# Kernel tuning notes

Measured on AMD Instinct MI355X. Metric: run time of the kernel, lower is better.

Reference implementation:

```python
"""One layer of a bidirectional hybrid encoder trunk (Hymba-style parallel head groups).

Layer (pre-RMSNorm, plain residual adds):
  x = x + 1/2 * SwiGLU_1(RMSNorm(x))                      macaron half-step FFN
  h = RMSNorm(x); P = h @ w_in                             single combined input projection
      P[:, :, :1536]  -> Hyena group   (v, x1, x2; 512 channels = 8 channel groups of 64)
      P[:, :, 1536:]  -> attention group (q, k, v; 8 heads x 64)
  y_hy = x2 * (H2 * (x1 * (H1 * v)))                       order-2 Hyena, bidirectional long convs
  y_at = mixture of dilated sliding-window attentions with ALiBi, merged by softmax denominators
  x = x + concat(RMSNorm(y_hy), RMSNorm(y_at)) @ w_out     single output projection
  x = x + 1/2 * SwiGLU_2(RMSNorm(x))                      macaron half-step FFN
  out = RMSNorm(x)
Input x: (BATCH, SEQ, D_MODEL) float32. Output: (BATCH, SEQ, D_MODEL).
"""
import math
import jax, jax.numpy as jnp
from jax import lax
import numpy as np

D_MODEL = 1024
BATCH = 8
SEQ = 2048
DEPTH = 1

D_MIX = D_MODEL
D_HYENA = D_MIX // 2
D_ATTN = D_MIX - D_HYENA
HEAD_DIM = 64
N_HEADS = D_ATTN // HEAD_DIM
HYENA_ORDER = 2
SHORT_CONV = 3
FILTER_EMB = 33
FILTER_BANDS = (FILTER_EMB - 1) // 2
FILTER_WIDTH = 64
N_DIRS = 2
DECAY_TARGET = 1e-2
FAST_DECAY_PCT = 0.3
SLOW_DECAY_PCT = 1.5
DILATED_PATTERNS = ((128, 1), (512, 4), (2048, 16))
D_FF = 2816
RMS_EPS = 1e-6
NEG_INF = -1e30


def rmsnorm(x, g):
    xf = x.astype(jnp.float32)
    y = xf * lax.rsqrt(jnp.mean(xf * xf, axis=-1, keepdims=True) + RMS_EPS)
    return (y * g.astype(jnp.float32)).astype(x.dtype)


def swiglu(h, w_gate, w_up, w_down):
    return (jax.nn.silu(h @ w_gate) * (h @ w_up)) @ w_down


def alibi_slopes():
    return jnp.asarray(np.array([2.0 ** (-8.0 * (i + 1) / N_HEADS) for i in range(N_HEADS)], np.float32))


def short_conv(u, w, b):
    L = u.shape[1]
    r = SHORT_CONV // 2
    up = jnp.pad(u, ((0, 0), (r, r), (0, 0)))
    y = b
    for i in range(SHORT_CONV):
        y = y + up[:, i:i + L] * w[i]
    return y


def hyena_filters(L, fw1, fb1, fw2, fb2, fw3, fb3, fw_out, f_freq):
    t = jnp.linspace(0.0, 1.0, L, dtype=jnp.float32)[:, None]
    w = 2.0 * math.pi * jnp.arange(L, dtype=jnp.float32)[:, None] / L
    f = jnp.linspace(1e-4, FILTER_BANDS - 1, FILTER_BANDS, dtype=jnp.float32)[None, :]
    z = jnp.concatenate([t, jnp.cos(f * w), -jnp.sin(f * w)], axis=-1)
    freq = f_freq.astype(jnp.float32)
    h = jnp.sin(freq * (z @ fw1.astype(jnp.float32) + fb1.astype(jnp.float32)))
    h = jnp.sin(freq * (h @ fw2.astype(jnp.float32) + fb2.astype(jnp.float32)))
    h = jnp.sin(freq * (h @ fw3.astype(jnp.float32) + fb3.astype(jnp.float32)))
    k = (h @ fw_out.astype(jnp.float32)).reshape(L, HYENA_ORDER, N_DIRS, D_HYENA)
    max_decay = math.log(DECAY_TARGET) / FAST_DECAY_PCT
    min_decay = math.log(DECAY_TARGET) / SLOW_DECAY_PCT
    deltas = jnp.linspace(min_decay, max_decay, D_HYENA, dtype=jnp.float32)
    decay = jnp.exp(-t * jnp.abs(deltas)[None, :])
    return k * decay[:, None, None, :]


def bidir_long_conv(u, h_fwd, h_bwd, skip):
    L = u.shape[1]
    h_full = jnp.concatenate([h_fwd, jnp.zeros_like(h_fwd[:1]), h_bwd[:0:-1]], axis=0)
    Hf = jnp.fft.rfft(h_full, axis=0)
    U = jnp.fft.rfft(u, n=2 * L, axis=1)
    y = jnp.fft.irfft(U * Hf[None], n=2 * L, axis=1)[:, :L]
    return y + u * skip


def hyena_mixer(u3, conv_w, conv_b, fw1, fb1, fw2, fb2, fw3, fb3, fw_out, f_freq, f_skip):
    L = u3.shape[1]
    u = short_conv(u3.astype(jnp.float32), conv_w.astype(jnp.float32), conv_b.astype(jnp.float32))
    v, x1, x2 = jnp.split(u, 3, axis=-1)
    filt = hyena_filters(L, fw1, fb1, fw2, fb2, fw3, fb3, fw_out, f_freq)
    skip = f_skip.astype(jnp.float32)
    z = v
    for o, gate in enumerate((x1, x2)):
        z = gate * bidir_long_conv(z, filt[:, o, 0], filt[:, o, 1], skip[o])
    return z


def dilated_window_attention(q, k, v, window, dilation, slopes):
    B, S, H, Dh = q.shape
    R = window // (2 * dilation)
    Lsub = S // dilation
    nblk = -(-Lsub // R)
    Lp = nblk * R

    def to_sub(a):
        return a.reshape(B, Lsub, dilation, H, Dh).transpose(0, 2, 3, 1, 4)

    qs, ks, vs = to_sub(q), to_sub(k), to_sub(v)
    qs = jnp.pad(qs, ((0, 0), (0, 0), (0, 0), (0, Lp - Lsub), (0, 0)))
    pad_kv = ((0, 0), (0, 0), (0, 0), (R, Lp - Lsub + R), (0, 0))
    ks, vs = jnp.pad(ks, pad_kv), jnp.pad(vs, pad_kv)
    qb = qs.reshape(B, dilation, H, nblk, R, Dh)

    def band(a):
        ab = a.reshape(B, dilation, H, nblk + 2, R, Dh)
        return jnp.concatenate([ab[:, :, :, :nblk], ab[:, :, :, 1:nblk + 1], ab[:, :, :, 2:]], axis=4)

    kb, vb = band(ks), band(vs)
    scores = jnp.einsum('bdhnqc,bdhnkc->bdhnqk', qb, kb) / math.sqrt(Dh)
    qi = jnp.arange(nblk)[:, None, None] * R + jnp.arange(R)[None, :, None]
    kj = jnp.arange(nblk)[:, None, None] * R + jnp.arange(3 * R)[None, None, :] - R
    rel = kj - qi
    valid = (jnp.abs(rel) <= R) & (kj >= 0) & (kj < Lsub)
    alibi = -slopes[:, None, None, None] * (dilation * jnp.abs(rel)).astype(jnp.float32)[None]
    scores = jnp.where(valid, scores + alibi[None, None], NEG_INF)
    m = jnp.max(scores, axis=-1, keepdims=True)
    p = jnp.exp(scores - m)
    den = jnp.sum(p, axis=-1, keepdims=True)
    out = jnp.einsum('bdhnqk,bdhnkc->bdhnqc', p, vb) / den
    lse = (m + jnp.log(den))[..., 0]
    out = out.reshape(B, dilation, H, Lp, Dh)[:, :, :, :Lsub].transpose(0, 3, 1, 2, 4).reshape(B, S, H, Dh)
    lse = lse.reshape(B, dilation, H, Lp)[..., :Lsub].transpose(0, 3, 1, 2).reshape(B, S, H)
    return out, lse


def dilated_attention_mixer(a3):
    B, S, _ = a3.shape
    a3 = a3.astype(jnp.float32)
    q, k, v = [t.reshape(B, S, N_HEADS, HEAD_DIM) for t in jnp.split(a3, 3, axis=-1)]
    slopes = alibi_slopes()
    outs, lses = [], []
    for window, dilation in DILATED_PATTERNS:
        o, l = dilated_window_attention(q, k, v, window, dilation, slopes)
        outs.append(o)
        lses.append(l)
    wts = jax.nn.softmax(jnp.stack(lses, axis=0), axis=0)
    out = jnp.sum(wts[..., None] * jnp.stack(outs, axis=0), axis=0)
    return out.reshape(B, S, D_ATTN)


def setup_inputs(seed: int = 0) -> dict:
    key = jax.random.key(seed)
    ks = jax.random.split(key, 32)
    f32 = jnp.float32
    nrm = lambda k, shape, s: jax.random.normal(k, shape, f32) * s
    gain = lambda k, n: 1.0 + 0.02 * jax.random.normal(k, (n,), f32)
    D, F = D_MODEL, D_FF
    return {
        "x": jax.random.normal(ks[0], (BATCH, SEQ, D), f32),
        "ffn1_norm_g": gain(ks[1], D),
        "ffn1_w_gate": nrm(ks[2], (D, F), D ** -0.5),
        "ffn1_w_up": nrm(ks[3], (D, F), D ** -0.5),
        "ffn1_w_down": nrm(ks[4], (F, D), F ** -0.5),
        "mix_norm_g": gain(ks[5], D),
        "w_in": nrm(ks[6], (D, 3 * D_HYENA + 3 * D_ATTN), D ** -0.5),
        "hy_conv_w": nrm(ks[7], (SHORT_CONV, 3 * D_HYENA), SHORT_CONV ** -0.5),
        "hy_conv_b": nrm(ks[8], (3 * D_HYENA,), 0.02),
        "hy_filt_w1": nrm(ks[9], (FILTER_EMB, FILTER_WIDTH), FILTER_EMB ** -0.5),
        "hy_filt_b1": nrm(ks[10], (FILTER_WIDTH,), 0.1),
        "hy_filt_w2": nrm(ks[11], (FILTER_WIDTH, FILTER_WIDTH), FILTER_WIDTH ** -0.5),
        "hy_filt_b2": nrm(ks[12], (FILTER_WIDTH,), 0.1),
        "hy_filt_w3": nrm(ks[13], (FILTER_WIDTH, FILTER_WIDTH), FILTER_WIDTH ** -0.5),
        "hy_filt_b3": nrm(ks[14], (FILTER_WIDTH,), 0.1),
        "hy_filt_w_out": nrm(ks[15], (FILTER_WIDTH, HYENA_ORDER * N_DIRS * D_HYENA), 0.1 * FILTER_WIDTH ** -0.5),
        "hy_filt_freq": 1.0 + 0.1 * jax.random.normal(ks[16], (FILTER_WIDTH,), f32),
        "hy_filt_skip": nrm(ks[17], (HYENA_ORDER, D_HYENA), 0.5),
        "hy_out_norm_g": gain(ks[18], D_HYENA),
        "attn_out_norm_g": gain(ks[19], D_ATTN),
        "w_out": nrm(ks[20], (D_MIX, D), D_MIX ** -0.5),
        "ffn2_norm_g": gain(ks[21], D),
        "ffn2_w_gate": nrm(ks[22], (D, F), D ** -0.5),
        "ffn2_w_up": nrm(ks[23], (D, F), D ** -0.5),
        "ffn2_w_down": nrm(ks[24], (F, D), F ** -0.5),
        "final_norm_g": gain(ks[25], D),
    }


def reference(x, ffn1_norm_g, ffn1_w_gate, ffn1_w_up, ffn1_w_down, mix_norm_g, w_in,
              hy_conv_w, hy_conv_b, hy_filt_w1, hy_filt_b1, hy_filt_w2, hy_filt_b2,
              hy_filt_w3, hy_filt_b3, hy_filt_w_out, hy_filt_freq, hy_filt_skip,
              hy_out_norm_g, attn_out_norm_g, w_out, ffn2_norm_g, ffn2_w_gate, ffn2_w_up,
              ffn2_w_down, final_norm_g):
    for _ in range(DEPTH):
        x = x + 0.5 * swiglu(rmsnorm(x, ffn1_norm_g), ffn1_w_gate, ffn1_w_up, ffn1_w_down)
        h = rmsnorm(x, mix_norm_g)
        proj = h @ w_in
        y_hy = hyena_mixer(proj[..., :3 * D_HYENA], hy_conv_w, hy_conv_b,
                           hy_filt_w1, hy_filt_b1, hy_filt_w2, hy_filt_b2,
                           hy_filt_w3, hy_filt_b3, hy_filt_w_out, hy_filt_freq, hy_filt_skip)
        y_at = dilated_attention_mixer(proj[..., 3 * D_HYENA:])
        y = jnp.concatenate([rmsnorm(y_hy, hy_out_norm_g), rmsnorm(y_at, attn_out_norm_g)], axis=-1)
        x = x + (y.astype(x.dtype) @ w_out)
        x = x + 0.5 * swiglu(rmsnorm(x, ffn2_norm_g), ffn2_w_gate, ffn2_w_up, ffn2_w_down)
    return rmsnorm(x, final_norm_g)
```

## Files before the change

kernel.hip:

```cpp
#include <hip/hip_runtime.h>
#include <hip/hip_cooperative_groups.h>
#include <cstdio>
#include <cstdint>
namespace cg = cooperative_groups;
namespace pg8 {
#define PG8_LAS __attribute__((address_space(3)))
typedef unsigned short bf16_t;
typedef short bf16x8 __attribute__((ext_vector_type(8)));
typedef float f32x4 __attribute__((ext_vector_type(4)));
typedef unsigned u32x4 __attribute__((ext_vector_type(4)));
constexpr int BM = 256, BK = 64, HALF = 128, HTB = HALF * BK * 2  , STAGE_BYTES = 8 * HTB, NXCD = 8, WGM = 8;

__host__ __device__ __forceinline__ int lds_byte(int r, int c) { const int st = (r >> 4) * 2 + (c >> 5), rr = r & 15, cc = c & 31, ob = rr * 64 + cc * 2; return st * 1024 + (ob ^ (((ob >> 9) & 1) << 5)); }
__host__ __device__ __forceinline__ void stage_rc(int b, int& R, int& C) { const int st = b / 1024, sb = b % 1024, swz = sb ^ (((sb >> 9) & 1) << 5); R = (st >> 1) * 16 + swz / 64; C = (st & 1) * 32 + (swz % 64) / 2; }
__host__ __device__ __forceinline__ int perm32(int rho) { const int n = rho >> 4, i = rho & 15; return 8 * (i >> 2) + 4 * n + (i & 3); }

struct Unit { int pm, pn, z; };
struct Gemm { const bf16_t* A; const bf16_t* Bt; int M, N, K; const bf16_t* A2; const bf16_t* Bt2; };

struct StaticOrder {
    int nM, nN, nwg, G, c;
    __host__ __device__ void init(int M, int N, int G_, int c_) { nM = M / BM; nN = N / BM; nwg = nM * nN; G = G_; c = c_; }
    __host__ __device__ bool next(int i, Unit& u) const {
        const long L = (long)i * G + c; if (L >= nwg) return false;
        int wgid = (int)L; { const int q = nwg / NXCD, r = nwg % NXCD, xcd = wgid % NXCD, off = wgid / NXCD; wgid = (xcd < r ? xcd * (q + 1) : r * (q + 1) + (xcd - r) * q) + off; }
        const int nig = WGM * nN, gid = wgid / nig, fm = gid * WGM, gsz = (nM - fm) < WGM ? (nM - fm) : WGM;
        u.pm = fm + ((wgid % nig) % gsz); u.pn = (wgid % nig) / gsz; u.z = 0; return true;
    }
    __device__ __forceinline__ void a_ready(const Unit&) const {}
    __device__ __forceinline__ void done(const Unit&) const {}
};

__device__ __forceinline__ unsigned cvt_pk_bf16(float lo, float hi) { unsigned r; asm volatile("v_cvt_pk_bf16_f32 %0, %1, %2" : "=v"(r) : "v"(lo), "v"(hi)); return r; }
typedef float f32x2 __attribute__((ext_vector_type(2)));
__device__ __forceinline__ f32x2 gelu_pk(f32x2 v) {
    const f32x2 av = __builtin_elementwise_abs(v), d = av * 0.2316418882f + 1.0f;
    f32x2 t; t.x = __builtin_amdgcn_rcpf(d.x); t.y = __builtin_amdgcn_rcpf(d.y);
    f32x2 q = t * 0.5307027145f + (-0.7265760135f); q = q * t + 0.7107068705f; q = q * t + (-0.142248368f); q = q * t + 0.127414796f; q = q * t;
    const f32x2 s = (v * v) * (-0.72134752044f);
    f32x2 e; e.x = __builtin_amdgcn_exp2f(s.x); e.y = __builtin_amdgcn_exp2f(s.y);
    const f32x2 m = v * (q * e), r = v - m;
    f32x2 o; o.x = v.x < 0.f ? m.x : r.x; o.y = v.y < 0.f ? m.y : r.y; return o;
}

struct EpiSwiglu {
    static constexpr bool PERM = true, AFTER_DRAIN = false;
    bf16_t* H; int ldh;
    __device__ __forceinline__ void operator()(const f32x4 (&acc)[2][2][4][2], const Unit& u, int wr, int wc, int fr, int fq) const {
        const int row0 = u.pm * BM + wr * 64 + fr, col0 = u.pn * HALF + wc * 32 + 8 * fq;
#pragma unroll
        for (int ai = 0; ai < 2; ++ai)
#pragma unroll
            for (int m = 0; m < 4; ++m) { bf16_t* rowp = H + (size_t)(row0 + ai * HALF + m * 16) * ldh + col0;
                float o[8];
#pragma unroll
                for (int n = 0; n < 2; ++n)
#pragma unroll
                    for (int e = 0; e < 4; ++e) { const float g = acc[ai][0][m][n][e], up = acc[ai][1][m][n][e];
                        const float sg = g * __builtin_amdgcn_rcpf(1.0f + __builtin_amdgcn_exp2f(-1.4426950408889634f * g)); o[n * 4 + e] = sg * up; }
                u32x4 w; w.x = cvt_pk_bf16(o[0], o[1]); w.y = cvt_pk_bf16(o[2], o[3]); w.z = cvt_pk_bf16(o[4], o[5]); w.w = cvt_pk_bf16(o[6], o[7]);
                *(u32x4*)rowp = w; }
    }
};
struct EpiResid {
    static constexpr bool PERM = false, AFTER_DRAIN = false;
    const float* base; float* out; int ldc; float scale;
    __device__ __forceinline__ void operator()(const f32x4 (&acc)[2][2][4][2], const Unit& u, int wr, int wc, int fr, int fq) const {
        const int row0 = u.pm * BM + wr * 64 + fr, col0 = u.pn * BM + wc * 32 + 4 * fq;
#pragma unroll
        for (int ai = 0; ai < 2; ++ai)
#pragma unroll
            for (int m = 0; m < 4; ++m) { const size_t off = (size_t)(row0 + ai * HALF + m * 16) * ldc + col0;
#pragma unroll
                for (int bj = 0; bj < 2; ++bj)
#pragma unroll
                    for (int n = 0; n < 2; ++n) { const f32x4 bs = *(const f32x4*)(base + off + bj * HALF + n * 16);
                        *(f32x4*)(out + off + bj * HALF + n * 16) = bs + acc[ai][bj][m][n] * scale; } }
    }
};
struct EpiStore2 {
    static constexpr bool PERM = true, AFTER_DRAIN = false;
    bf16_t* O0; int ld0; bf16_t* O1; int ld1;
    __device__ __forceinline__ void operator()(const f32x4 (&acc)[2][2][4][2], const Unit& u, int wr, int wc, int fr, int fq) const {
        bf16_t* O = u.z ? O1 : O0; const int ldc = u.z ? ld1 : ld0;
        const int row0 = u.pm * BM + wr * 64 + fr, col0 = u.pn * BM + wc * 32 + 8 * fq;
#pragma unroll
        for (int ai = 0; ai < 2; ++ai)
#pragma unroll
            for (int m = 0; m < 4; ++m) { bf16_t* rowp = O + (size_t)(row0 + ai * HALF + m * 16) * ldc + col0;
#pragma unroll
                for (int bj = 0; bj < 2; ++bj) { const f32x4 v0 = acc[ai][bj][m][0], v1 = acc[ai][bj][m][1];
                    u32x4 w; w.x = cvt_pk_bf16(v0[0], v0[1]); w.y = cvt_pk_bf16(v0[2], v0[3]); w.z = cvt_pk_bf16(v1[0], v1[1]); w.w = cvt_pk_bf16(v1[2], v1[3]);
                    *(u32x4*)(rowp + bj * HALF) = w; } }
    }
};
struct WinOrder {
    StaticOrder so;
    __host__ __device__ void init(int G_, int c_) { so.init(64 * BM, 12 * BM, G_, c_); }
    __host__ __device__ bool next(int i, Unit& u) const {
        Unit v; if (!so.next(i, v)) return false;
        if (v.pn < 6) { u.pm = v.pn; u.pn = v.pm; u.z = 0; } else { u.pm = v.pm; u.pn = v.pn - 6; u.z = 1; }
        return true;
    }
    __device__ __forceinline__ void a_ready(const Unit&) const {}
    __device__ __forceinline__ void done(const Unit&) const {}
};
template <class Epi, class Sched, bool ALIGN_EPI = false, bool SP2 = false>
__device__ __forceinline__ void gemm_phase(PG8_LAS unsigned char* lds, const Gemm g, const Sched& S, const Epi& E) {
    int tid_ = threadIdx.x; asm volatile("" : "+v"(tid_));
    const int tid = tid_, wid = __builtin_amdgcn_readfirstlane(tid >> 6), lane = tid & 63, wr = wid >> 2, wc = wid & 3, fr = lane & 15, fq = lane >> 4;
    const int K = g.K, nt = K / BK;
    unsigned voffA[2], voffB[2];
#pragma unroll
    for (int i = 0; i < 2; ++i) { int R, C; stage_rc(tid * 16 + i * 8192, R, C); const int Rb = Epi::PERM ? ((R & ~31) + perm32(R & 31)) : R;
        voffA[i] = (unsigned)(R * K + C) * 2u; voffB[i] = (unsigned)(Rb * K + C) * 2u; }
    const size_t kstep = (size_t)(BK * 2);
    const size_t hstep = (size_t)HALF * K * 2;
    const size_t tstep = 2 * hstep;
    const unsigned ldsw = (unsigned)wid * 1024u;
    const int aoff = lds_byte(wr * 64 + fr, fq * 8), boff = lds_byte(wc * 32 + fr, fq * 8);
#define PG8_SA(b, h) (((b) * 2 + (h)) * HTB)
#define PG8_SB(b, h) ((4 + (b) * 2 + (h)) * HTB)
#define PG8_STAGE(bufoff, gbase, voff) do { _Pragma("unroll") for (int _i = 0; _i < 2; ++_i) \
        __builtin_amdgcn_global_load_lds((const unsigned*)((const char*)(gbase) + (voff)[_i]), (PG8_LAS unsigned*)(lds + (bufoff) + ldsw + _i * 8192), 16, 0, 0); } while (0)
#define PG8_LDA(dst, b, h) do { _Pragma("unroll") for (int m = 0; m < 4; ++m) _Pragma("unroll") for (int k = 0; k < 2; ++k) dst[m][k] = *(const PG8_LAS bf16x8*)(lds + PG8_SA(b, h) + aoff + m * 2048 + k * 1024); } while (0)
#define PG8_LDB(dst, b, h) do { _Pragma("unroll") for (int n = 0; n < 2; ++n) _Pragma("unroll") for (int k = 0; k < 2; ++k) dst[n][k] = *(const PG8_LAS bf16x8*)(lds + PG8_SB(b, h) + boff + n * 2048 + k * 1024); } while (0)
#define PG8_MMA(ai, bj, At, Bt) do { __builtin_amdgcn_s_setprio(1); _Pragma("unroll") for (int m = 0; m < 4; ++m) _Pragma("unroll") for (int n = 0; n < 2; ++n) _Pragma("unroll") for (int k = 0; k < 2; ++k) \
        acc[ai][bj][m][n] = __builtin_amdgcn_mfma_f32_16x16x32_bf16(Bt[n][k], At[m][k], acc[ai][bj][m][n], 0, 0, 0); __builtin_amdgcn_s_setprio(0); } while (0)
#define PG8_WAIT_V(n) asm volatile("s_waitcnt vmcnt(" #n ")" ::: "memory")
#define PG8_WAIT_L(n) asm volatile("s_waitcnt lgkmcnt(" #n ")" ::: "memory")
#define PG8_BAR __builtin_amdgcn_s_barrier()
#define PG8_SCHED __builtin_amdgcn_sched_barrier(0)
    Unit cur, nxt; int ui = 0;
    if (!S.next(0, cur)) return;
    f32x4 acc[2][2][4][2];
#pragma unroll
    for (int a = 0; a < 2; ++a)
#pragma unroll
        for (int b = 0; b < 2; ++b)
#pragma unroll
            for (int m = 0; m < 4; ++m)
#pragma unroll
                for (int n = 0; n < 2; ++n) acc[a][b][m][n] = (f32x4){0.f, 0.f, 0.f, 0.f};
    bf16x8 At[4][2], B0[2][2], B1[2][2];
    const char* cA = (const char*)(cur.z ? g.A2 : g.A) + (size_t)cur.pm * tstep; const char* cB = (const char*)(cur.z ? g.Bt2 : g.Bt) + (size_t)cur.pn * tstep;
    S.a_ready(cur);
    if constexpr (SP2) {
        PG8_STAGE(PG8_SB(0, 0), cB, voffB); PG8_STAGE(PG8_SB(0, 1), cB + hstep, voffB); PG8_STAGE(PG8_SA(0, 0), cA, voffA); PG8_STAGE(PG8_SA(0, 1), cA + hstep, voffA);
        if (wr == 1) PG8_BAR;
        PG8_WAIT_V(2); PG8_BAR;
        PG8_STAGE(PG8_SB(1, 0), cB + kstep, voffB); PG8_STAGE(PG8_SA(1, 0), cA + kstep, voffA); PG8_STAGE(PG8_SB(1, 1), cB + hstep + kstep, voffB);
        PG8_WAIT_V(6); PG8_BAR;
    } else {
        PG8_STAGE(PG8_SB(0, 0), cB, voffB); PG8_STAGE(PG8_SA(0, 0), cA, voffA); PG8_STAGE(PG8_SB(0, 1), cB + hstep, voffB); PG8_STAGE(PG8_SA(0, 1), cA + hstep, voffA);
        if (wr == 1) PG8_BAR;
        PG8_WAIT_V(4); PG8_BAR;
        PG8_STAGE(PG8_SB(1, 0), cB + kstep, voffB); PG8_STAGE(PG8_SA(1, 0), cA + kstep, voffA); PG8_STAGE(PG8_SB(1, 1), cB + hstep + kstep, voffB);
        PG8_WAIT_V(6); PG8_BAR;
    }
    for (;;) {
        const bool has_next = S.next(ui + 1, nxt);
        const char* nA = has_next ? (const char*)(nxt.z ? g.A2 : g.A) + (size_t)nxt.pm * tstep : cA; const char* nB = has_next ? (const char*)(nxt.z ? g.Bt2 : g.Bt) + (size_t)nxt.pn * tstep : cB;
        for (int t = 0; t < nt; t += 2) {
            const bool last = (t == nt - 2);
            const char* a1 = cA + (size_t)(t + 1) * kstep;
            const char* a2 = last ? nA : cA + (size_t)(t + 2) * kstep; const char* b2 = last ? nB : cB + (size_t)(t + 2) * kstep;
            const char* a3 = a2 + kstep; const char* b3 = b2 + kstep;
            if (last && has_next) S.a_ready(nxt);
            if constexpr (SP2) {
            PG8_LDB(B0, 0, 0); PG8_LDB(B1, 0, 1); PG8_SCHED; PG8_LDA(At, 0, 0); PG8_STAGE(PG8_SA(1, 1), a1 + hstep, voffA);
            PG8_WAIT_V(8); PG8_WAIT_L(0); PG8_BAR; PG8_MMA(0, 0, At, B0); PG8_MMA(0, 1, At, B1); PG8_BAR; PG8_SCHED;
            PG8_LDA(At, 0, 1); PG8_STAGE(PG8_SB(0, 0), b2, voffB); PG8_STAGE(PG8_SB(0, 1), b2 + hstep, voffB); PG8_STAGE(PG8_SA(0, 0), a2, voffA);
            PG8_WAIT_V(8); PG8_WAIT_L(0); PG8_BAR; PG8_MMA(1, 0, At, B0); PG8_MMA(1, 1, At, B1); PG8_BAR; PG8_SCHED;
            PG8_LDB(B0, 1, 0); PG8_LDB(B1, 1, 1); PG8_SCHED; PG8_LDA(At, 1, 0); PG8_STAGE(PG8_SA(0, 1), a2 + hstep, voffA);
            PG8_WAIT_V(8); PG8_WAIT_L(0); PG8_BAR; PG8_MMA(0, 0, At, B0); PG8_MMA(0, 1, At, B1); PG8_BAR; PG8_SCHED;
            PG8_LDA(At, 1, 1); PG8_STAGE(PG8_SB(1, 0), b3, voffB); PG8_STAGE(PG8_SB(1, 1), b3 + hstep, voffB); PG8_STAGE(PG8_SA(1, 0), a3, voffA);
            PG8_WAIT_V(8); PG8_WAIT_L(0); PG8_BAR; PG8_MMA(1, 0, At, B0); PG8_MMA(1, 1, At, B1); PG8_BAR; PG8_SCHED;
            } else {
            PG8_LDB(B0, 0, 0); PG8_SCHED; PG8_LDA(At, 0, 0); PG8_STAGE(PG8_SA(1, 1), a1 + hstep, voffA);
            PG8_WAIT_L(8); PG8_BAR; PG8_WAIT_L(0); PG8_MMA(0, 0, At, B0); PG8_BAR; PG8_SCHED;
            PG8_LDB(B1, 0, 1); PG8_STAGE(PG8_SB(0, 0), b2, voffB);
            PG8_BAR; PG8_WAIT_L(0); PG8_MMA(0, 1, At, B1); PG8_BAR;
            PG8_LDA(At, 0, 1); PG8_STAGE(PG8_SA(0, 0), a2, voffA);
            PG8_BAR; PG8_WAIT_L(0); PG8_MMA(1, 0, At, B0); PG8_BAR; PG8_SCHED;
            PG8_STAGE(PG8_SB(0, 1), b2 + hstep, voffB);
            PG8_WAIT_V(6); PG8_BAR; PG8_MMA(1, 1, At, B1); PG8_BAR;
            PG8_LDB(B0, 1, 0); PG8_SCHED; PG8_LDA(At, 1, 0); PG8_STAGE(PG8_SA(0, 1), a2 + hstep, voffA);
            PG8_WAIT_L(8); PG8_BAR; PG8_WAIT_L(0); PG8_MMA(0, 0, At, B0); PG8_BAR; PG8_SCHED;
            PG8_LDB(B1, 1, 1); PG8_STAGE(PG8_SB(1, 0), b3, voffB);
            PG8_BAR; PG8_WAIT_L(0); PG8_MMA(0, 1, At, B1); PG8_BAR;
            PG8_LDA(At, 1, 1); PG8_STAGE(PG8_SA(1, 0), a3, voffA);
            PG8_BAR; PG8_WAIT_L(0); PG8_MMA(1, 0, At, B0); PG8_BAR; PG8_SCHED;
            PG8_STAGE(PG8_SB(1, 1), b3 + hstep, voffB);
            PG8_WAIT_V(6); PG8_BAR; PG8_MMA(1, 1, At, B1); PG8_BAR;
            }
        }
        if constexpr (ALIGN_EPI) { if (wr == 0) PG8_BAR; }
        if constexpr (!Epi::AFTER_DRAIN) { E(acc, cur, wr, wc, fr, fq); S.done(cur); }
        if (!has_next) break;
#pragma unroll
        for (int a = 0; a < 2; ++a)
#pragma unroll
            for (int b = 0; b < 2; ++b)
#pragma unroll
                for (int m = 0; m < 4; ++m)
#pragma unroll
                    for (int n = 0; n < 2; ++n) acc[a][b][m][n] = (f32x4){0.f, 0.f, 0.f, 0.f};
        cur = nxt; cA = nA; cB = nB; ++ui;
        if constexpr (ALIGN_EPI) { if (wr == 1) PG8_BAR; }
    }
    PG8_WAIT_V(0);
    if constexpr (!ALIGN_EPI) { if (wr == 0) PG8_BAR; }
    PG8_BAR;
    if constexpr (Epi::AFTER_DRAIN) { E.fused(acc, cur, wr, wc, fr, fq, lds, wid, lane); S.done(cur); }
#undef PG8_SA
#undef PG8_SB
#undef PG8_STAGE
#undef PG8_LDA
#undef PG8_LDB
#undef PG8_MMA
#undef PG8_WAIT_V
#undef PG8_WAIT_L
#undef PG8_BAR
#undef PG8_SCHED
}
}
constexpr int NWAVES = 8;
constexpr int M = 16384, D = 1024, FF = 2816, NBATCH = 8, SEQ = 2048, DH = 512, NQKV = 1536;
constexpr float RMS_EPS = 1e-6f;
constexpr int LDS_BYTES = 147456;
constexpr size_t MiB = 1u << 20;
constexpr size_t WS_W1A = 0, WS_W1D = 11 * MiB, WS_WIN = 17 * MiB, WS_WOUT = 23 * MiB, WS_W2A = 25 * MiB, WS_W2D = 36 * MiB;
constexpr size_t WS_XN = 42 * MiB;
constexpr size_t WS_H = 74 * MiB;
constexpr size_t WS_PT = 74 * MiB;
constexpr size_t WS_QKV = 122 * MiB;
constexpr size_t WS_YHT = 170 * MiB;
constexpr size_t WS_YA = 186 * MiB;
constexpr size_t WS_Y = 202 * MiB;
constexpr size_t WS_G = 234 * MiB;
constexpr size_t WS_H3 = 242 * MiB;
constexpr size_t WS_BAR = 243 * MiB;
constexpr size_t WS_END = 244 * MiB;

#define LAS __attribute__((address_space(3)))
typedef unsigned short bf16;
typedef float f32x4 __attribute__((ext_vector_type(4)));
typedef unsigned u32x4 __attribute__((ext_vector_type(4)));
typedef unsigned u32x2 __attribute__((ext_vector_type(2)));
typedef short bf16x8 __attribute__((ext_vector_type(8)));
typedef short s16x4 __attribute__((ext_vector_type(4)));
#define LDS_WAIT() asm volatile("s_waitcnt lgkmcnt(0)" ::: "memory")
using pg8::cvt_pk_bf16;
__device__ __forceinline__ float bf2f(unsigned v) { return __uint_as_float(v << 16); }
__device__ __forceinline__ unsigned f2bf(float f) { return cvt_pk_bf16(f, 0.f) & 0xffffu; }
__device__ __forceinline__ float wave_sum(float v) {
#pragma unroll
    for (int o = 1; o < 64; o <<= 1) v += __shfl_xor(v, o);
    return v;
}

struct Params { const float* in[26]; float* out; unsigned char* ws; };
enum { I_X = 0, I_G1, I_WG1, I_WU1, I_WD1, I_GMIX, I_WIN, I_CW, I_CB, I_FW1, I_FB1, I_FW2, I_FB2, I_FW3, I_FB3, I_FWO, I_FREQ, I_SKIP, I_GHY, I_GAT, I_WOUT, I_G2, I_WG2, I_WU2, I_WD2, I_GFIN };

__device__ __forceinline__ void p0_transpose_item(const float* W, int K, int N, bf16* WT, int k0, int n0, int drow0, LAS float* scr, int lane) {
#pragma unroll 8
    for (int i = 0; i < 32; ++i) { const int kk = 2 * i + (lane >> 5); scr[kk * 33 + (lane & 31)] = W[(size_t)(k0 + kk) * N + n0 + (lane & 31)]; }
    LDS_WAIT();
    const int c = lane & 7;
#pragma unroll
    for (int j = 0; j < 4; ++j) { const int n = (lane >> 3) + 8 * j; const LAS float* s = scr + (8 * c) * 33 + n;
        u32x4 o; o.x = cvt_pk_bf16(s[0 * 33], s[1 * 33]); o.y = cvt_pk_bf16(s[2 * 33], s[3 * 33]); o.z = cvt_pk_bf16(s[4 * 33], s[5 * 33]); o.w = cvt_pk_bf16(s[6 * 33], s[7 * 33]);
        *(u32x4*)(WT + (size_t)(drow0 + n) * K + k0 + 8 * c) = o; }
    LDS_WAIT();
}
__device__ __forceinline__ void p0_transpose_mat(const float* W, int K, int N, bf16* WT, int mode, int item, LAS float* scr, int lane) {
    const int nblk = N / 32, kb = item / nblk, nb = item % nblk, n0 = 32 * nb;
    const int drow0 = mode == 0 ? n0 : (256 * (n0 / 128) + (n0 % 128) + (mode == 2 ? 128 : 0));
    p0_transpose_item(W, K, N, WT, 64 * kb, n0, drow0, scr, lane);
}
__device__ __forceinline__ void rms_row_to_bf16(const float* xrow, const float* g, bf16* orow, int lane) {
    const f32x4* xr = (const f32x4*)xrow + lane; const f32x4* gr = (const f32x4*)g + lane;
    f32x4 v[4]; float s = 0.f;
#pragma unroll
    for (int j = 0; j < 4; ++j) { v[j] = xr[64 * j]; s += (v[j].x * v[j].x + v[j].y * v[j].y) + (v[j].z * v[j].z + v[j].w * v[j].w); }
    const float rstd = 1.0f / sqrtf(wave_sum(s) * (1.f / D) + RMS_EPS);
    u32x2* o8 = (u32x2*)orow + lane;
#pragma unroll
    for (int j = 0; j < 4; ++j) { const f32x4 gv = gr[64 * j]; u32x2 w; w.x = cvt_pk_bf16(v[j].x * rstd * gv.x, v[j].y * rstd * gv.y); w.y = cvt_pk_bf16(v[j].z * rstd * gv.z, v[j].w * rstd * gv.w); o8[64 * j] = w; }
}
__device__ __forceinline__ void rms_row_to_f32(const float* xrow, const float* g, float* orow, int lane) {
    const f32x4* xr = (const f32x4*)xrow + lane; const f32x4* gr = (const f32x4*)g + lane;
    f32x4 v[4]; float s = 0.f;
#pragma unroll
    for (int j = 0; j < 4; ++j) { v[j] = xr[64 * j]; s += (v[j].x * v[j].x + v[j].y * v[j].y) + (v[j].z * v[j].z + v[j].w * v[j].w); }
    const float rstd = 1.0f / sqrtf(wave_sum(s) * (1.f / D) + RMS_EPS);
    f32x4* o = (f32x4*)orow + lane;
#pragma unroll
    for (int j = 0; j < 4; ++j) { const f32x4 gv = gr[64 * j]; o[64 * j] = v[j] * rstd * gv; }
}

__device__ __forceinline__ void filt_stage1(const Params& p, LAS unsigned char* lds, int tid) {
    const int wave = tid >> 6, j = tid & 63;
    LAS float* zb = (LAS float*)lds + wave * 192; LAS float* ha = zb + 64; LAS float* hb = zb + 128;
    LAS float* w1l = (LAS float*)(lds + 8192); LAS float* w2l = w1l + 33 * 64; LAS float* w3l = w2l + 64 * 64;
    float* H3 = (float*)(p.ws + WS_H3);
    for (int i = tid; i < 33 * 64; i += NWAVES * 64) w1l[i] = p.in[I_FW1][i];
    for (int i = tid; i < 64 * 64; i += NWAVES * 64) { w2l[i] = p.in[I_FW2][i]; w3l[i] = p.in[I_FW3][i]; }
    const float fq = p.in[I_FREQ][j], b1 = p.in[I_FB1][j], b2 = p.in[I_FB2][j], b3 = p.in[I_FB3][j];
    __syncthreads();
    for (int base = blockIdx.x * 8; base < SEQ; base += gridDim.x * 8) {
        const int pos = base + wave;
        const float tl = (float)pos / 2047.0f, w = (6.283185307179586f * (float)pos) / 2048.0f;
        if (j < 33) { float z; if (j == 0) z = tl; else { const int i = (j - 1) & 15; const float f = 1e-4f + (float)i * ((15.0f - 1e-4f) / 15.0f); z = (j <= 16) ? cosf(f * w) : -sinf(f * w); } zb[j] = z; }
        __syncthreads();
        { float a = b1;
#pragma unroll
          for (int i = 0; i < 33; ++i) a += zb[i] * w1l[i * 64 + j];
          ha[j] = sinf(fq * a); }
        __syncthreads();
        { float a = b2;
#pragma unroll
          for (int i = 0; i < 64; ++i) a += ha[i] * w2l[i * 64 + j];
          hb[j] = sinf(fq * a); }
        __syncthreads();
        { float a = b3;
#pragma unroll
          for (int i = 0; i < 64; ++i) a += hb[i] * w3l[i * 64 + j];
          H3[pos * 64 + j] = sinf(fq * a); }
        __syncthreads();
    }
}
__device__ __forceinline__ void filt_stage2(const Params& p, LAS unsigned char* lds, int tid) {
    LAS float* wl = (LAS float*)lds;
    const float* H3 = (const float*)(p.ws + WS_H3); bf16* G = (bf16*)(p.ws + WS_G);
    const int e = tid & 7, ps = tid >> 3;
    for (int cb = blockIdx.x; cb < 256; cb += gridDim.x) {
        const int col = 8 * cb + e, o = col >> 10, dir = (col >> 9) & 1, c = col & 511;
        __syncthreads();
        wl[(tid & 7) * 64 + (tid >> 3)] = p.in[I_FWO][(size_t)(tid >> 3) * 2048 + 8 * cb + (tid & 7)];
        __syncthreads();
        const float ad = 3.0701134573253943f + (float)c * ((15.350567286626972f - 3.0701134573253943f) / 511.0f);
        bf16* gp = G + (size_t)(c * 2 + o) * 4096;
        const LAS f32x4* wv = (const LAS f32x4*)(wl + e * 64);
#pragma unroll 1
        for (int k = 0; k < 32; ++k) {
            const int pos = 64 * k + ps; const f32x4* hr = (const f32x4*)(H3 + (size_t)pos * 64);
            float acc = 0.f;
#pragma unroll
            for (int q = 0; q < 16; ++q) { const f32x4 hv = hr[q], w4 = wv[q]; acc += (hv.x * w4.x + hv.y * w4.y) + (hv.z * w4.z + hv.w * w4.w); }
            const float val = acc * expf(-((float)pos / 2047.0f) * ad);
            if (dir == 0) gp[2048 + pos] = (bf16)f2bf(val); else if (pos > 0) gp[2048 - pos] = (bf16)f2bf(val); else gp[0] = 0;
        }
    }
    __syncthreads();
}

__device__ __forceinline__ float sconv(const bf16* row, int t, float w0, float w1, float w2, float bias) {
    float a = bias + w1 * bf2f(row[t]);
    if (t > 0) a += w0 * bf2f(row[t - 1]);
    if (t < SEQ - 1) a += w2 * bf2f(row[t + 1]);
    return a;
}
__device__ __forceinline__ void conv_unit_scalar(const Params& p, LAS unsigned char* lds, int c, int tid) {
    LAS float* g = (LAS float*)lds;
    LAS bf16* zA = (LAS bf16*)(lds + 16384);
    LAS bf16* zB = (LAS bf16*)(lds + 16384 + 32768);
    const bf16* PT = (const bf16*)(p.ws + WS_PT); const bf16* G = (const bf16*)(p.ws + WS_G); bf16* YHT = (bf16*)(p.ws + WS_YHT);
    const float* cw = p.in[I_CW]; const float* cb = p.in[I_CB];
    float x1c[4][8], x2c[4][8];
    {
        const float v0 = cw[c], v1 = cw[1536 + c], v2 = cw[3072 + c], vb = cb[c];
        const float a0 = cw[512 + c], a1 = cw[1536 + 512 + c], a2 = cw[3072 + 512 + c], ab = cb[512 + c];
        const float b0 = cw[1024 + c], b1 = cw[1536 + 1024 + c], b2 = cw[3072 + 1024 + c], bb = cb[1024 + c];
#pragma unroll
        for (int k = 0; k < 4; ++k)
#pragma unroll
            for (int b = 0; b < 8; ++b) { const int t = tid + 512 * k;
                zA[b * 2048 + t] = (bf16)f2bf(sconv(PT + (size_t)c * M + b * SEQ, t, v0, v1, v2, vb));
                x1c[k][b] = sconv(PT + (size_t)(512 + c) * M + b * SEQ, t, a0, a1, a2, ab);
                x2c[k][b] = sconv(PT + (size_t)(1024 + c) * M + b * SEQ, t, b0, b1, b2, bb); }
    }
    for (int o = 0; o < 2; ++o) {
        __syncthreads();
#pragma unroll
        for (int e = 0; e < 8; ++e) { const int idx = tid + 512 * e; g[idx] = bf2f(G[(size_t)(c * 2 + o) * 4096 + idx]); }
        __syncthreads();
        const LAS bf16* zin = o ? zB : zA;
        float acc[4][8];
#pragma unroll
        for (int k = 0; k < 4; ++k)
#pragma unroll
            for (int b = 0; b < 8; ++b) acc[k][b] = 0.f;
        for (int s = 0; s < SEQ; ++s) {
            float zv[8];
#pragma unroll
            for (int b = 0; b < 8; ++b) zv[b] = bf2f(zin[b * 2048 + s]);
#pragma unroll
            for (int k = 0; k < 4; ++k) { const float gv = g[2048 + tid + 512 * k - s];
#pragma unroll
                for (int b = 0; b < 8; ++b) acc[k][b] += gv * zv[b]; }
        }
        const float skip = p.in[I_SKIP][o * 512 + c];
#pragma unroll
        for (int k = 0; k < 4; ++k)
#pragma unroll
            for (int b = 0; b < 8; ++b) { const int t = tid + 512 * k; const float y = acc[k][b] + bf2f(zin[b * 2048 + t]) * skip;
                if (o == 0) zB[b * 2048 + t] = (bf16)f2bf(x1c[k][b] * y); else YHT[(size_t)c * M + b * SEQ + t] = (bf16)f2bf(x2c[k][b] * y); }
    }
    __syncthreads();
}
#define XB_TMO      128
#define XB_XCNT(j)  (256  + 64 * (j))
#define XB_XSUB(j)  (1280 + 64 * (j))
#define XB_XGEN(j)  (2304 + 64 * (j))
#define XB_TOP      3328
#define XB_TOPGEN   3392
#define XCD_BAR_WORDS 3456
#define XB_SPIN_CAP (1u << 18)

__device__ __forceinline__ unsigned xb_ld(unsigned* p)              { return __hip_atomic_load(p, __ATOMIC_RELAXED, __HIP_MEMORY_SCOPE_AGENT); }
__device__ __forceinline__ unsigned xb_add(unsigned* p, unsigned v) { return __hip_atomic_fetch_add(p, v, __ATOMIC_RELAXED, __HIP_MEMORY_SCOPE_AGENT); }
__device__ __forceinline__ unsigned xb_xcc_id() { return (unsigned)__builtin_amdgcn_s_getreg((3 << 11) | 20) & 0xFu; }
#define XB_SPIN(cond, bar) do { unsigned _sp = 0; while (cond) { __builtin_amdgcn_s_sleep(1); \
    if ((++_sp & 255u) == 0u) { if (xb_ld(&(bar)[XB_TMO])) break; if (_sp > XB_SPIN_CAP) { atomicAdd(&(bar)[XB_TMO], 1u); break; } } } } while (0)

struct XcdBarrier {
    unsigned* bar; unsigned x;
    volatile LAS unsigned* st;
};

__device__ __forceinline__ XcdBarrier xcd_barrier_post(unsigned* bar, volatile LAS unsigned* st) {
    XcdBarrier b; b.bar = bar; b.x = xb_xcc_id(); b.st = st;
    if (threadIdx.x == 0) (void)xb_add(&bar[XB_XCNT(b.x)], 1u);
    return b;
}
__device__ __forceinline__ void xcd_barrier_complete(unsigned* bar, unsigned x, unsigned& nloc, unsigned& nx) {
    const unsigned G = gridDim.x * gridDim.y * gridDim.z;
    unsigned sum, cnt, mine, sp = 0u;
    for (;;) {
        sum = 0u; cnt = 0u; mine = 0u;
#pragma unroll
        for (unsigned j = 0; j < 16; ++j) { const unsigned c = xb_ld(&bar[XB_XCNT(j)]); sum += c; cnt += (c > 0u) ? 1u : 0u; mine = (j == x) ? c : mine; }
        if (sum == G) break;
        __builtin_amdgcn_s_sleep(1);
        if ((++sp & 255u) == 0u) { if (xb_ld(&bar[XB_TMO])) break; if (sp > XB_SPIN_CAP) { atomicAdd(&bar[XB_TMO], 1u); break; } }
    }
    nloc = mine > 0u ? mine : 1u; nx = cnt > 0u ? cnt : 1u;
}

__device__ __forceinline__ void xcd_barrier(const XcdBarrier& b) {
    asm volatile("s_waitcnt vmcnt(0)" ::: "memory");
    __syncthreads();
    if (threadIdx.x == 0) {
        unsigned* bar = b.bar;
        __builtin_amdgcn_s_waitcnt(0);
        unsigned nloc = b.st[0], nx = b.st[1];
        if (nloc == 0u) { xcd_barrier_complete(bar, b.x, nloc, nx); b.st[0] = nloc; b.st[1] = nx; }
        const unsigned old = xb_add(&bar[XB_XSUB(b.x)], 1u);
        const unsigned gen = old / nloc;
        if (old + 1u == (gen + 1u) * nloc) {
            __builtin_amdgcn_fence(__ATOMIC_RELEASE, "agent");
            asm volatile("s_waitcnt vmcnt(0)" ::: "memory");
            const unsigned og = xb_add(&bar[XB_TOP], 1u);
            const unsigned tg = og / nx;
            if (og + 1u == (tg + 1u) * nx) xb_add(&bar[XB_TOPGEN], 1u);
            else XB_SPIN(xb_ld(&bar[XB_TOPGEN]) == tg, bar);
            __builtin_amdgcn_fence(__ATOMIC_ACQUIRE, "agent");
            xb_add(&bar[XB_XGEN(b.x)], 1u);
            asm volatile("s_waitcnt vmcnt(0)" ::: "memory");
        } else {
            XB_SPIN(xb_ld(&bar[XB_XGEN(b.x)]) == gen, bar);
            __builtin_amdgcn_fence(__ATOMIC_ACQUIRE, "agent");
            asm volatile("s_waitcnt vmcnt(0)" ::: "memory");
        }
    }
    __syncthreads();
}
constexpr int CV_GCS = 8224, CV_ZBLK = 79, CV_ZA = 8 * CV_GCS, CV_ZB = CV_ZA + CV_ZBLK * 512;
static_assert(CV_ZB + CV_ZBLK * 512 <= LDS_BYTES - 64, "conv LDS map");
__device__ __forceinline__ void conv_build_gc(LAS unsigned char* lds, int tid, const u32x4 lo, const u32x4 hi) {
    const unsigned d[8] = {lo.x, lo.y, lo.z, lo.w, hi.x, hi.y, hi.z, hi.w};
#pragma unroll
    for (int s = 0; s < 8; ++s) {
        unsigned w[4];
#pragma unroll
        for (int j = 0; j < 4; ++j) { const int x = 8 + s - 2 * j, m = x >> 1;
            if (x & 1) w[j] = __builtin_amdgcn_alignbit(d[m], d[m], 16);
            else w[j] = (d[m] & 0xffffu) | (d[m - 1] & 0xffff0000u); }
        *(LAS u32x4*)(lds + s * CV_GCS + tid * 16) = (u32x4){w[0], w[1], w[2], w[3]};
    }
}
__device__ __forceinline__ void conv_mma(LAS unsigned char* lds, int zoff, int wave, int lane, f32x4 (&acc)[4][2]) {
    const int fr = lane & 15, fq = lane >> 4;
    const int Dlo = 8 * wave - 63, Dhi = 8 * wave + 7;
    const LAS unsigned char* ap = lds + (fr & 7) * CV_GCS + (8 * fq - 8 * (fr >> 3) + 2048) * 2 - 64 * Dlo;
    const LAS unsigned char* zp = lds + zoff + ((fr >> 3) + 7 + 8 * wave - Dlo) * 512 + (fr & 7) * 64 + fq * 16;
#pragma unroll
    for (int jt = 0; jt < 4; ++jt) { acc[jt][0] = (f32x4){0.f, 0.f, 0.f, 0.f}; acc[jt][1] = (f32x4){0.f, 0.f, 0.f, 0.f}; }
    bf16x8 a0 = *(const LAS bf16x8*)ap, a1 = *(const LAS bf16x8*)(ap - 32), bv[4];
#pragma unroll
    for (int jt = 0; jt < 4; ++jt) bv[jt] = *(const LAS bf16x8*)(zp + 1024 * jt);
#pragma unroll 2
    for (int i = 0; i <= Dhi - Dlo; ++i) {
        const int in = i < Dhi - Dlo ? i + 1 : i;
        const bf16x8 na0 = *(const LAS bf16x8*)(ap - 64 * in), na1 = *(const LAS bf16x8*)(ap - 64 * in - 32);
        bf16x8 nb[4];
#pragma unroll
        for (int jt = 0; jt < 4; ++jt) nb[jt] = *(const LAS bf16x8*)(zp + 1024 * jt - 512 * in);
#pragma unroll
        for (int jt = 0; jt < 4; ++jt) {
            acc[jt][0] = __builtin_amdgcn_mfma_f32_16x16x32_bf16(a0, bv[jt], acc[jt][0], 0, 0, 0);
            acc[jt][1] = __builtin_amdgcn_mfma_f32_16x16x32_bf16(a1, bv[jt], acc[jt][1], 0, 0, 0); }
        a0 = na0; a1 = na1;
#pragma unroll
        for (int jt = 0; jt < 4; ++jt) bv[jt] = nb[jt];
    }
}
__device__ __forceinline__ f32x4 sconv4(const bf16* row, int t0, float w0, float w1, float w2, float bias) {
    const u32x2 v = *(const u32x2*)(row + t0);
    const float c0 = bf2f(v.x & 0xffffu), c1 = bf2f(v.x >> 16), c2 = bf2f(v.y & 0xffffu), c3 = bf2f(v.y >> 16);
    const float pm = t0 > 0 ? bf2f(row[t0 - 1]) : 0.f, pp = t0 + 4 < SEQ ? bf2f(row[t0 + 4]) : 0.f;
    f32x4 o; o.x = bias + w0 * pm + w1 * c0 + w2 * c1; o.y = bias + w0 * c0 + w1 * c1 + w2 * c2; o.z = bias + w0 * c1 + w1 * c2 + w2 * c3; o.w = bias + w0 * c2 + w1 * c3 + w2 * pp;
    return o;
}
__device__ __forceinline__ void conv_unit_mfma(const Params& p, LAS unsigned char* lds, int c, int tid) {
    const int lane = tid & 63, wave = __builtin_amdgcn_readfirstlane(tid >> 6), fr = lane & 15, fq = lane >> 4, nb = fr >> 3, b = fr & 7;
    const bf16* PT = (const bf16*)(p.ws + WS_PT); const bf16* G = (const bf16*)(p.ws + WS_G); bf16* YHT = (bf16*)(p.ws + WS_YHT);
    const float* cw = p.in[I_CW]; const float* cb = p.in[I_CB];
    u32x4 glo[2], ghi[2];
#pragma unroll
    for (int o = 0; o < 2; ++o) { const bf16* gp = G + (size_t)(c * 2 + o) * 4096 + 4088 - 8 * tid; glo[o] = *(const u32x4*)gp;
        if (tid > 0) ghi[o] = *(const u32x4*)(gp + 8); else { unsigned zz; asm volatile("v_mov_b32 %0, 0" : "=v"(zz)); ghi[o] = (u32x4){zz, zz, zz, zz}; } }
    __syncthreads();
    { unsigned zz; asm volatile("v_mov_b32 %0, 0" : "=v"(zz));
#pragma unroll
        for (int k = 0; k < 2; ++k) { const int q = tid + 512 * k; if (q < 960) { const int z = q >= 480, r = q - 480 * z;
            *(LAS u32x4*)(lds + (z ? CV_ZB : CV_ZA) + (r < 224 ? r * 16 : 71 * 512 + (r - 224) * 16)) = (u32x4){zz, zz, zz, zz}; } } }
    f32x4 x1c[4][2], x2c[4][2];
    {
        const float v0 = cw[c], v1 = cw[1536 + c], v2 = cw[3072 + c], vb = cb[c];
        const float a0 = cw[512 + c], a1 = cw[1536 + 512 + c], a2 = cw[3072 + 512 + c], ab = cb[512 + c];
        const float b0 = cw[1024 + c], b1 = cw[1536 + 1024 + c], b2 = cw[3072 + 1024 + c], bb = cb[1024 + c];
#pragma unroll
        for (int jt = 0; jt < 4; ++jt)
#pragma unroll
            for (int h = 0; h < 2; ++h) { const int P = 8 * wave + 2 * jt + nb, t0 = 32 * P + 16 * h + 4 * fq;
                const f32x4 v = sconv4(PT + (size_t)c * M + b * SEQ, t0, v0, v1, v2, vb);
                u32x2 w; w.x = cvt_pk_bf16(v.x, v.y); w.y = cvt_pk_bf16(v.z, v.w);
                *(LAS u32x2*)(lds + CV_ZA + (P + 7) * 512 + b * 64 + (16 * h + 4 * fq) * 2) = w;
                x1c[jt][h] = sconv4(PT + (size_t)(512 + c) * M + b * SEQ, t0, a0, a1, a2, ab);
                x2c[jt][h] = sconv4(PT + (size_t)(1024 + c) * M + b * SEQ, t0, b0, b1, b2, bb); }
    }
#pragma unroll
    for (int o = 0; o < 2; ++o) {
        if (o == 1) __syncthreads();
        conv_build_gc(lds, tid, glo[o], ghi[o]);
        __syncthreads();
        f32x4 acc[4][2];
        const int zoff = o ? CV_ZB : CV_ZA;
        conv_mma(lds, zoff, wave, lane, acc);
        const float skip = p.in[I_SKIP][o * 512 + c];
#pragma unroll
        for (int jt = 0; jt < 4; ++jt)
#pragma unroll
            for (int h = 0; h < 2; ++h) { const int P = 8 * wave + 2 * jt + nb, t0 = 32 * P + 16 * h + 4 * fq;
                const u32x2 zi = *(const LAS u32x2*)(lds + zoff + (P + 7) * 512 + b * 64 + (16 * h + 4 * fq) * 2);
                f32x4 y; y.x = acc[jt][h].x + bf2f(zi.x & 0xffffu) * skip; y.y = acc[jt][h].y + bf2f(zi.x >> 16) * skip; y.z = acc[jt][h].z + bf2f(zi.y & 0xffffu) * skip; y.w = acc[jt][h].w + bf2f(zi.y >> 16) * skip;
                const f32x4 gate = o ? x2c[jt][h] : x1c[jt][h]; y = y * gate;
                u32x2 w; w.x = cvt_pk_bf16(y.x, y.y); w.y = cvt_pk_bf16(y.z, y.w);
                if (o == 0) *(LAS u32x2*)(lds + CV_ZB + (P + 7) * 512 + b * 64 + (16 * h + 4 * fq) * 2) = w;
                else *(u32x2*)(YHT + (size_t)c * M + b * SEQ + t0) = w; }
    }
}
typedef short v4i16_t __attribute__((ext_vector_type(4)));
__device__ __forceinline__ s16x4 vtr(const LAS unsigned char* p) { return __builtin_bit_cast(s16x4, __builtin_amdgcn_ds_read_tr16_b64_v4i16((LAS v4i16_t*)p)); }
constexpr int ATT_VROW = 144;
constexpr int ATT_WAVE_LDS = 32 * ATT_VROW;
constexpr int ATT_NPAIR = 23;
__device__ __forceinline__ void att_pair_params(int pi, int tq0, int& st, int& kb) {
    if (pi < 5) { st = 16; kb = tq0 - 1024 + 512 * pi; }
    else if (pi < 11) { st = 4; kb = tq0 - 256 + 128 * (pi - 5); }
    else { st = 1; kb = tq0 - 64 + 32 * (pi - 11); }
}
__device__ __forceinline__ void att_load(const bf16* QKVb, int h, int st, int kb, int lane, bf16x8 (&kf)[2][2], u32x4 (&vv)[4]) {
    const int fr = lane & 15, fq = lane >> 4;
#pragma unroll
    for (int ab = 0; ab < 2; ++ab) { int tk = kb + st * (16 * ab + fr); tk = tk < 0 ? 0 : (tk > SEQ - 1 ? SEQ - 1 : tk);
        const bf16* kp = QKVb + (size_t)tk * NQKV + 512 + h * 64 + 8 * fq;
        kf[ab][0] = *(const bf16x8*)kp; kf[ab][1] = *(const bf16x8*)(kp + 32); }
#pragma unroll
    for (int e = 0; e < 4; ++e) { int tk = kb + st * (8 * e + (lane >> 3)); tk = tk < 0 ? 0 : (tk > SEQ - 1 ? SEQ - 1 : tk);
        vv[e] = *(const u32x4*)(QKVb + (size_t)tk * NQKV + 1024 + h * 64 + (lane & 7) * 8); }
}
__device__ __forceinline__ void attn_item(const Params& p, LAS unsigned char* vl, int item, int lane) {
    const int rcls = item & 15, stile = (item >> 4) & 7, h = (item >> 7) & 7, b = item >> 10;
    const int fr = lane & 15, fq = lane >> 4;
    const bf16* QKVb = (const bf16*)(p.ws + WS_QKV) + (size_t)b * SEQ * NQKV;
    const int tq0 = 256 * stile + rcls, tq = tq0 + 16 * fr;
    bf16x8 qf[2];
    { const bf16* qp = QKVb + (size_t)tq * NQKV + h * 64 + 8 * fq; qf[0] = *(const bf16x8*)qp; qf[1] = *(const bf16x8*)(qp + 32); }
    const float LOG2E = 1.4426950408889634f, NEG = -1e30f;
    const float slope2 = __builtin_amdgcn_exp2f(-(float)(h + 1)) * LOG2E, sc2 = 0.125f * LOG2E;
    float m = NEG, lpart = 0.f; f32x4 oacc[4];
#pragma unroll
    for (int mt = 0; mt < 4; ++mt) oacc[mt] = (f32x4){0.f, 0.f, 0.f, 0.f};
    bf16x8 kf[2][2], kfn[2][2]; u32x4 vv[4], vvn[4];
    int st, kb; att_pair_params(0, tq0, st, kb); att_load(QKVb, h, st, kb, lane, kf, vv);
    for (int pi = 0; pi < ATT_NPAIR; ++pi) {
        int stn = st, kbn = kb;
        if (pi + 1 < ATT_NPAIR) { att_pair_params(pi + 1, tq0, stn, kbn); att_load(QKVb, h, stn, kbn, lane, kfn, vvn); }
        f32x4 s[2];
#pragma unroll
        for (int ab = 0; ab < 2; ++ab) { s[ab] = (f32x4){0.f, 0.f, 0.f, 0.f};
            s[ab] = __builtin_amdgcn_mfma_f32_16x16x32_bf16(kf[ab][0], qf[0], s[ab], 0, 0, 0);
            s[ab] = __builtin_amdgcn_mfma_f32_16x16x32_bf16(kf[ab][1], qf[1], s[ab], 0, 0, 0); }
        float sv[8]; float mx = NEG;
#pragma unroll
        for (int ab = 0; ab < 2; ++ab)
#pragma unroll
            for (int r = 0; r < 4; ++r) { const int tk = kb + st * (16 * ab + 4 * fq + r); const int dl = tk - tq, adl = dl < 0 ? -dl : dl;
                const bool valid = ((unsigned)tk < (unsigned)SEQ) && (adl <= 64 * st);
                const float x = s[ab][r] * sc2 - slope2 * (float)adl; sv[ab * 4 + r] = valid ? x : NEG; mx = fmaxf(mx, sv[ab * 4 + r]); }
        mx = fmaxf(mx, __shfl_xor(mx, 16)); mx = fmaxf(mx, __shfl_xor(mx, 32));
        const float mnew = fmaxf(m, mx), alpha = __builtin_amdgcn_exp2f(m - mnew); m = mnew;
        float pv[8], ps = 0.f;
#pragma unroll
        for (int i = 0; i < 8; ++i) { pv[i] = sv[i] > -1e29f ? __builtin_amdgcn_exp2f(sv[i] - mnew) : 0.f; ps += pv[i]; }
        lpart = lpart * alpha + ps;
#pragma unroll
        for (int mt = 0; mt < 4; ++mt) oacc[mt] = oacc[mt] * alpha;
        u32x4 pw; pw.x = cvt_pk_bf16(pv[0], pv[1]); pw.y = cvt_pk_bf16(pv[2], pv[3]); pw.z = cvt_pk_bf16(pv[4], pv[5]); pw.w = cvt_pk_bf16(pv[6], pv[7]);
        const bf16x8 pb = __builtin_bit_cast(bf16x8, pw);
        asm volatile("" ::: "memory");
#pragma unroll
        for (int e = 0; e < 4; ++e) *(LAS u32x4*)(vl + (8 * e + (lane >> 3)) * ATT_VROW + (lane & 7) * 16) = vv[e];
        LDS_WAIT();
        const LAS unsigned char* va = vl + (4 * fq + (fr >> 2)) * ATT_VROW + (fr & 3) * 8;
#pragma unroll
        for (int mt = 0; mt < 4; ++mt) { const s16x4 lo = vtr(va + mt * 32), hi = vtr(va + 16 * ATT_VROW + mt * 32);
            const bf16x8 vf = (bf16x8){lo[0], lo[1], lo[2], lo[3], hi[0], hi[1], hi[2], hi[3]};
            oacc[mt] = __builtin_amdgcn_mfma_f32_16x16x32_bf16(vf, pb, oacc[mt], 0, 0, 0); }
        LDS_WAIT();
        st = stn; kb = kbn;
#pragma unroll
        for (int ab = 0; ab < 2; ++ab) { kf[ab][0] = kfn[ab][0]; kf[ab][1] = kfn[ab][1]; }
#pragma unroll
        for (int e = 0; e < 4; ++e) vv[e] = vvn[e];
    }
    float l = lpart; l += __shfl_xor(l, 16); l += __shfl_xor(l, 32);
    const float inv = 1.0f / l;
    bf16* yp = (bf16*)(p.ws + WS_YA) + (size_t)(b * SEQ + tq) * DH + h * 64 + 4 * fq;
#pragma unroll
    for (int mt = 0; mt < 4; ++mt) { u32x2 w; w.x = cvt_pk_bf16(oacc[mt][0] * inv, oacc[mt][1] * inv); w.y = cvt_pk_bf16(oacc[mt][2] * inv, oacc[mt][3] * inv); *(u32x2*)(yp + 16 * mt) = w; }
}

__device__ __forceinline__ void mixnorm_unit(const Params& p, LAS unsigned char* lds, int unit, int tid) {
    constexpr int RS = 136;
    const int m0 = unit * 64, lane = tid & 63, wave = tid >> 6;
    const bf16* YHT = (const bf16*)(p.ws + WS_YHT); const bf16* YA = (const bf16*)(p.ws + WS_YA); bf16* Y = (bf16*)(p.ws + WS_Y);
    __syncthreads();
    { const u32x4* src = (const u32x4*)(YHT + (size_t)tid * M + m0);
#pragma unroll
        for (int q = 0; q < 8; ++q) { const u32x4 v = src[q]; LAS unsigned* d = (LAS unsigned*)(lds + tid * RS + q * 16); d[0] = v.x; d[1] = v.y; d[2] = v.z; d[3] = v.w; } }
    __syncthreads();
    const float* ghy = p.in[I_GHY]; const float* gat = p.in[I_GAT];
    for (int k = 0; k < 8; ++k) {
        const int tok = 8 * wave + k, mrow = m0 + tok;
        float v[8]; float s = 0.f;
#pragma unroll
        for (int q = 0; q < 4; ++q) { const int c = 2 * lane + 128 * q;
            v[2 * q] = bf2f(*(const LAS bf16*)(lds + c * RS + tok * 2)); v[2 * q + 1] = bf2f(*(const LAS bf16*)(lds + (c + 1) * RS + tok * 2));
            s += v[2 * q] * v[2 * q] + v[2 * q + 1] * v[2 * q + 1]; }
        const float rstd = 1.0f / sqrtf(wave_sum(s) * (1.f / DH) + RMS_EPS);
#pragma unroll
        for (int q = 0; q < 4; ++q) { const int c = 2 * lane + 128 * q;
            *(unsigned*)(Y + (size_t)mrow * D + c) = cvt_pk_bf16(v[2 * q] * rstd * ghy[c], v[2 * q + 1] * rstd * ghy[c + 1]); }
        const u32x4 a = *(const u32x4*)(YA + (size_t)mrow * DH + 8 * lane);
        float w[8]; w[0] = bf2f(a.x & 0xffffu); w[1] = bf2f(a.x >> 16); w[2] = bf2f(a.y & 0xffffu); w[3] = bf2f(a.y >> 16); w[4] = bf2f(a.z & 0xffffu); w[5] = bf2f(a.z >> 16); w[6] = bf2f(a.w & 0xffffu); w[7] = bf2f(a.w >> 16);
        float s2 = 0.f;
#pragma unroll
        for (int e = 0; e < 8; ++e) s2 += w[e] * w[e];
        const float rstd2 = 1.0f / sqrtf(wave_sum(s2) * (1.f / DH) + RMS_EPS);
        const f32x4 g0 = *(const f32x4*)(gat + 8 * lane), g1 = *(const f32x4*)(gat + 8 * lane + 4);
        u32x4 o; o.x = cvt_pk_bf16(w[0] * rstd2 * g0.x, w[1] * rstd2 * g0.y); o.y = cvt_pk_bf16(w[2] * rstd2 * g0.z, w[3] * rstd2 * g0.w);
        o.z = cvt_pk_bf16(w[4] * rstd2 * g1.x, w[5] * rstd2 * g1.y); o.w = cvt_pk_bf16(w[6] * rstd2 * g1.z, w[7] * rstd2 * g1.w);
        *(u32x4*)(Y + (size_t)mrow * D + DH + 8 * lane) = o;
    }
}

__device__ __forceinline__ int launder(int v) { asm volatile("" : "+v"(v)); return v; }
__global__ void __launch_bounds__(NWAVES * 64, 2) fwd_kernel(Params p) {
    extern __shared__ __attribute__((aligned(16))) unsigned char lds_raw[];
    LAS unsigned char* lds = (LAS unsigned char*)lds_raw;
    cg::grid_group grid = cg::this_grid();
#define TID() launder((int)threadIdx.x)
#define WAVE() __builtin_amdgcn_readfirstlane((int)(threadIdx.x >> 6))
#define GW() (bx * NWAVES + WAVE())
    const int G = gridDim.x, bx = blockIdx.x;
    const int NGW = G * NWAVES;
    unsigned char* ws = p.ws;
    volatile LAS unsigned* MISC = (volatile LAS unsigned*)(lds + LDS_BYTES - 64);
    unsigned* barw = (unsigned*)(ws + WS_BAR);
    if (threadIdx.x < 16) MISC[threadIdx.x] = 0u;
    if (bx == 0) for (int i = threadIdx.x; i < XCD_BAR_WORDS; i += NWAVES * 64) __hip_atomic_store(barw + i, 0u, __ATOMIC_RELAXED, __HIP_MEMORY_SCOPE_AGENT);
    __syncthreads();
    bf16* W1A = (bf16*)(ws + WS_W1A); bf16* W1D = (bf16*)(ws + WS_W1D); bf16* WIN = (bf16*)(ws + WS_WIN); bf16* WOUT = (bf16*)(ws + WS_WOUT);
    bf16* W2A = (bf16*)(ws + WS_W2A); bf16* W2D = (bf16*)(ws + WS_W2D); bf16* XN = (bf16*)(ws + WS_XN); bf16* HB = (bf16*)(ws + WS_H);
    bf16* PT = (bf16*)(ws + WS_PT); bf16* QKV = (bf16*)(ws + WS_QKV); bf16* Y = (bf16*)(ws + WS_Y);

    {
        const int lane = TID() & 63, gw = GW();
        LAS float* scr = (LAS float*)(lds + WAVE() * 16384);
        constexpr int I_UP = 16 * 88, I_DN = 44 * 32, I_IN = 16 * 96, I_OUT = 16 * 32;
        constexpr int NITEMS = 2 * (2 * I_UP + I_DN) + I_IN + I_OUT;
        for (int it = gw; it < NITEMS; it += NGW) {
            int r = it;
            if (r < I_UP) { p0_transpose_mat(p.in[I_WG1], D, FF, W1A, 1, r, scr, lane); continue; } r -= I_UP;
            if (r < I_UP) { p0_transpose_mat(p.in[I_WU1], D, FF, W1A, 2, r, scr, lane); continue; } r -= I_UP;
            if (r < I_DN) { p0_transpose_mat(p.in[I_WD1], FF, D, W1D, 0, r, scr, lane); continue; } r -= I_DN;
            if (r < I_UP) { p0_transpose_mat(p.in[I_WG2], D, FF, W2A, 1, r, scr, lane); continue; } r -= I_UP;
            if (r < I_UP) { p0_transpose_mat(p.in[I_WU2], D, FF, W2A, 2, r, scr, lane); continue; } r -= I_UP;
            if (r < I_DN) { p0_transpose_mat(p.in[I_WD2], FF, D, W2D, 0, r, scr, lane); continue; } r -= I_DN;
            if (r < I_IN) { p0_transpose_mat(p.in[I_WIN], D, 3072, WIN, 0, r, scr, lane); continue; } r -= I_IN;
            p0_transpose_mat(p.in[I_WOUT], D, D, WOUT, 0, r, scr, lane);
        }
        { const int ln = TID() & 63; for (int m = gw; m < M; m += NGW) rms_row_to_bf16(p.in[I_X] + (size_t)m * D, p.in[I_G1], XN + (size_t)m * D, ln); }
        __syncthreads();
        filt_stage1(p, lds, TID());
    }
    grid.sync();
    const XcdBarrier bar = xcd_barrier_post(barw, MISC + 8);
    filt_stage2(p, lds, TID());
    {
        pg8::Gemm g{XN, W1A, M, 2 * FF, D, nullptr, nullptr}; pg8::StaticOrder S; S.init(M, 2 * FF, G, bx);
        pg8::EpiSwiglu E{HB, FF};
        pg8::gemm_phase<pg8::EpiSwiglu, pg8::StaticOrder, true, true>(lds, g, S, E);
    }
    xcd_barrier(bar);
    {
        pg8::Gemm g{HB, W1D, M, D, FF, nullptr, nullptr}; pg8::StaticOrder S; S.init(M, D, G, bx);
        pg8::EpiResid E{p.in[I_X], p.out, D, 0.5f};
        pg8::gemm_phase<pg8::EpiResid, pg8::StaticOrder, true, true>(lds, g, S, E);
    }
    xcd_barrier(bar);
    { const int ln = TID() & 63, gw = GW(); for (int m = gw; m < M; m += NGW) rms_row_to_bf16(p.out + (size_t)m * D, p.in[I_GMIX], XN + (size_t)m * D, ln); }
    xcd_barrier(bar);
    {
        pg8::Gemm g{WIN, XN, 0, 0, D, XN, WIN + (size_t)NQKV * D}; pg8::WinOrder S; S.init(G, bx);
        pg8::EpiStore2 E{PT, M, QKV, NQKV};
        pg8::gemm_phase<pg8::EpiStore2, pg8::WinOrder, true, true>(lds, g, S, E);
    }
    xcd_barrier(bar);
    { const int td = TID(); for (int c = bx; c < DH; c += G) conv_unit_mfma(p, lds, c, td); }
    __syncthreads();
    { const int ln = TID() & 63, gw = GW(); for (int it = gw; it < 8192; it += NGW) attn_item(p, lds + WAVE() * ATT_WAVE_LDS, it, ln); }
    xcd_barrier(bar);
    { const int td = TID(); for (int u = bx; u < M / 64; u += G) mixnorm_unit(p, lds, u, td); }
    __syncthreads();
    xcd_barrier(bar);
    {
        pg8::Gemm g{Y, WOUT, M, D, D, nullptr, nullptr}; pg8::StaticOrder S; S.init(M, D, G, bx);
        pg8::EpiResid E{p.out, p.out, D, 1.0f};
        pg8::gemm_phase<pg8::EpiResid, pg8::StaticOrder, true, true>(lds, g, S, E);
    }
    xcd_barrier(bar);
    { const int ln = TID() & 63, gw = GW(); for (int m = gw; m < M; m += NGW) rms_row_to_bf16(p.out + (size_t)m * D, p.in[I_G2], XN + (size_t)m * D, ln); }
    xcd_barrier(bar);
    {
        pg8::Gemm g{XN, W2A, M, 2 * FF, D, nullptr, nullptr}; pg8::StaticOrder S; S.init(M, 2 * FF, G, bx);
        pg8::EpiSwiglu E{HB, FF};
        pg8::gemm_phase<pg8::EpiSwiglu, pg8::StaticOrder, true, true>(lds, g, S, E);
    }
    xcd_barrier(bar);
    {
        pg8::Gemm g{HB, W2D, M, D, FF, nullptr, nullptr}; pg8::StaticOrder S; S.init(M, D, G, bx);
        pg8::EpiResid E{p.out, p.out, D, 0.5f};
        pg8::gemm_phase<pg8::EpiResid, pg8::StaticOrder, true, true>(lds, g, S, E);
    }
    xcd_barrier(bar);
    { const int ln = TID() & 63, gw = GW(); for (int m = gw; m < M; m += NGW) rms_row_to_f32(p.out + (size_t)m * D, p.in[I_GFIN], p.out + (size_t)m * D, ln); }
}

extern "C" void kernel_launch(void* const* d_in, const int* in_sizes, int n_in, void* d_out, int out_size, void* d_ws, size_t ws_size, hipStream_t stream) {
    static int grid = 0;
    if (grid == 0) {
        if (n_in != 26 || in_sizes[0] != M * D || out_size != M * D || ws_size < WS_END) { fprintf(stderr, "kernel_launch: unexpected shapes (n_in %d, in0 %d, out %d, ws %zu)\n", n_in, n_in > 0 ? in_sizes[0] : -1, out_size, ws_size); grid = -1; return; }
        int dev = 0, cus = 0, per_cu = 0;
        hipGetDevice(&dev); hipDeviceGetAttribute(&cus, hipDeviceAttributeMultiprocessorCount, dev);
        if (hipFuncSetAttribute((const void*)fwd_kernel, hipFuncAttributeMaxDynamicSharedMemorySize, LDS_BYTES) != hipSuccess) { fprintf(stderr, "kernel_launch: hipFuncSetAttribute failed\n"); grid = -1; return; }
        if (hipOccupancyMaxActiveBlocksPerMultiprocessor(&per_cu, (const void*)fwd_kernel, NWAVES * 64, LDS_BYTES) != hipSuccess || per_cu < 1) { fprintf(stderr, "kernel_launch: occupancy query says %d blocks per CU\n", per_cu); (void)hipGetLastError(); grid = -1; return; }
        grid = cus;
    }
    if (grid < 0) return;
    Params prm{};
    for (int i = 0; i < 26; ++i) prm.in[i] = (const float*)d_in[i];
    prm.out = (float*)d_out; prm.ws = (unsigned char*)d_ws;
    void* args[] = {&prm};
    hipError_t e = hipLaunchCooperativeKernel((const void*)fwd_kernel, dim3(grid), dim3(NWAVES * 64), args, LDS_BYTES, stream);
    if (e != hipSuccess) fprintf(stderr, "kernel_launch: cooperative launch failed: %s (grid %d)\n", hipGetErrorString(e), grid);
}
```

Baseline: 1.120 ms.

## Fuse RMSNorm into GEMM epilogues via atomic row sums; restructure filter gen and attention

```diff
diff --git a/kernel.hip b/kernel.hip
--- a/kernel.hip
+++ b/kernel.hip
@@ -43,20 +43,22 @@
     f32x2 o; o.x = v.x < 0.f ? m.x : r.x; o.y = v.y < 0.f ? m.y : r.y; return o;
 }
 
+typedef unsigned u32x2 __attribute__((ext_vector_type(2)));
 struct EpiSwiglu {
     static constexpr bool PERM = true, AFTER_DRAIN = false;
-    bf16_t* H; int ldh;
+    bf16_t* H; int ldh; const float* rowss;
     __device__ __forceinline__ void operator()(const f32x4 (&acc)[2][2][4][2], const Unit& u, int wr, int wc, int fr, int fq) const {
         const int row0 = u.pm * BM + wr * 64 + fr, col0 = u.pn * HALF + wc * 32 + 8 * fq;
 #pragma unroll
         for (int ai = 0; ai < 2; ++ai)
 #pragma unroll
             for (int m = 0; m < 4; ++m) { bf16_t* rowp = H + (size_t)(row0 + ai * HALF + m * 16) * ldh + col0;
+                const float rs = rowss ? 1.0f / sqrtf(__hip_atomic_load(rowss + row0 + ai * HALF + m * 16, __ATOMIC_RELAXED, __HIP_MEMORY_SCOPE_AGENT) * (1.0f / 1024.0f) + 1e-6f) : 1.0f;
                 float o[8];
 #pragma unroll
                 for (int n = 0; n < 2; ++n)
 #pragma unroll
-                    for (int e = 0; e < 4; ++e) { const float g = acc[ai][0][m][n][e], up = acc[ai][1][m][n][e];
+                    for (int e = 0; e < 4; ++e) { const float g = acc[ai][0][m][n][e] * rs, up = acc[ai][1][m][n][e] * rs;
                         const float sg = g * __builtin_amdgcn_rcpf(1.0f + __builtin_amdgcn_exp2f(-1.4426950408889634f * g)); o[n * 4 + e] = sg * up; }
                 u32x4 w; w.x = cvt_pk_bf16(o[0], o[1]); w.y = cvt_pk_bf16(o[2], o[3]); w.z = cvt_pk_bf16(o[4], o[5]); w.w = cvt_pk_bf16(o[6], o[7]);
                 *(u32x4*)rowp = w; }
@@ -65,31 +67,52 @@
 struct EpiResid {
     static constexpr bool PERM = false, AFTER_DRAIN = false;
     const float* base; float* out; int ldc; float scale;
+    bf16_t* xn; const float* gain; float* rowss;
     __device__ __forceinline__ void operator()(const f32x4 (&acc)[2][2][4][2], const Unit& u, int wr, int wc, int fr, int fq) const {
         const int row0 = u.pm * BM + wr * 64 + fr, col0 = u.pn * BM + wc * 32 + 4 * fq;
+        f32x4 gv[2][2];
+#pragma unroll
+        for (int bj = 0; bj < 2; ++bj)
+#pragma unroll
+            for (int n = 0; n < 2; ++n) gv[bj][n] = xn ? *(const f32x4*)(gain + col0 + bj * HALF + n * 16) : (f32x4){1.f, 1.f, 1.f, 1.f};
 #pragma unroll
         for (int ai = 0; ai < 2; ++ai)
 #pragma unroll
-            for (int m = 0; m < 4; ++m) { const size_t off = (size_t)(row0 + ai * HALF + m * 16) * ldc + col0;
+            for (int m = 0; m < 4; ++m) { const size_t off = (size_t)(row0 + ai * HALF + m * 16) * ldc + col0; float ss = 0.f;
 #pragma unroll
                 for (int bj = 0; bj < 2; ++bj)
 #pragma unroll
                     for (int n = 0; n < 2; ++n) { const f32x4 bs = *(const f32x4*)(base + off + bj * HALF + n * 16);
-                        *(f32x4*)(out + off + bj * HALF + n * 16) = bs + acc[ai][bj][m][n] * scale; } }
+                        const f32x4 o = bs + acc[ai][bj][m][n] * scale;
+                        *(f32x4*)(out + off + bj * HALF + n * 16) = o;
+                        ss += (o[0] * o[0] + o[1] * o[1]) + (o[2] * o[2] + o[3] * o[3]);
+                        if (xn) { const f32x4 t = o * gv[bj][n]; u32x2 w; w.x = cvt_pk_bf16(t[0], t[1]); w.y = cvt_pk_bf16(t[2], t[3]); *(u32x2*)(xn + off + bj * HALF + n * 16) = w; } }
+                if (rowss) { ss += __shfl_xor(ss, 16); ss += __shfl_xor(ss, 32); if (fq == 0) atomicAdd(rowss + row0 + ai * HALF + m * 16, ss); } }
     }
 };
 struct EpiStore2 {
     static constexpr bool PERM = true, AFTER_DRAIN = false;
-    bf16_t* O0; int ld0; bf16_t* O1; int ld1;
+    bf16_t* O0; int ld0; bf16_t* O1; int ld1; const float* tokss;
     __device__ __forceinline__ void operator()(const f32x4 (&acc)[2][2][4][2], const Unit& u, int wr, int wc, int fr, int fq) const {
         bf16_t* O = u.z ? O1 : O0; const int ldc = u.z ? ld1 : ld0;
         const int row0 = u.pm * BM + wr * 64 + fr, col0 = u.pn * BM + wc * 32 + 8 * fq;
+        f32x4 cs[2][2];
+        if (u.z == 0) {
+#pragma unroll
+            for (int bj = 0; bj < 2; ++bj)
+#pragma unroll
+                for (int n = 0; n < 2; ++n) { f32x4 t;
+#pragma unroll
+                    for (int e = 0; e < 4; ++e) t[e] = 1.0f / sqrtf(__hip_atomic_load(tokss + col0 + bj * HALF + 4 * n + e, __ATOMIC_RELAXED, __HIP_MEMORY_SCOPE_AGENT) * (1.0f / 1024.0f) + 1e-6f);
+                    cs[bj][n] = t; }
+        } else { cs[0][0] = cs[0][1] = cs[1][0] = cs[1][1] = (f32x4){1.f, 1.f, 1.f, 1.f}; }
 #pragma unroll
         for (int ai = 0; ai < 2; ++ai)
 #pragma unroll
             for (int m = 0; m < 4; ++m) { bf16_t* rowp = O + (size_t)(row0 + ai * HALF + m * 16) * ldc + col0;
-#pragma unroll
-                for (int bj = 0; bj < 2; ++bj) { const f32x4 v0 = acc[ai][bj][m][0], v1 = acc[ai][bj][m][1];
+                const float rs = u.z ? 1.0f / sqrtf(__hip_atomic_load(tokss + row0 + ai * HALF + m * 16, __ATOMIC_RELAXED, __HIP_MEMORY_SCOPE_AGENT) * (1.0f / 1024.0f) + 1e-6f) : 1.0f;
+#pragma unroll
+                for (int bj = 0; bj < 2; ++bj) { const f32x4 v0 = acc[ai][bj][m][0] * cs[bj][0] * rs, v1 = acc[ai][bj][m][1] * cs[bj][1] * rs;
                     u32x4 w; w.x = cvt_pk_bf16(v0[0], v0[1]); w.y = cvt_pk_bf16(v0[2], v0[3]); w.z = cvt_pk_bf16(v1[0], v1[1]); w.w = cvt_pk_bf16(v1[2], v1[3]);
                     *(u32x4*)(rowp + bj * HALF) = w; } }
     }
@@ -239,7 +262,7 @@
 constexpr size_t WS_YA = 186 * MiB;
 constexpr size_t WS_Y = 202 * MiB;
 constexpr size_t WS_G = 234 * MiB;
-constexpr size_t WS_H3 = 242 * MiB;
+constexpr size_t WS_SS = 242 * MiB;
 constexpr size_t WS_BAR = 243 * MiB;
 constexpr size_t WS_END = 244 * MiB;
 
@@ -247,7 +270,7 @@
 typedef unsigned short bf16;
 typedef float f32x4 __attribute__((ext_vector_type(4)));
 typedef unsigned u32x4 __attribute__((ext_vector_type(4)));
-typedef unsigned u32x2 __attribute__((ext_vector_type(2)));
+using pg8::u32x2;
 typedef short bf16x8 __attribute__((ext_vector_type(8)));
 typedef short s16x4 __attribute__((ext_vector_type(4)));
 #define LDS_WAIT() asm volatile("s_waitcnt lgkmcnt(0)" ::: "memory")
@@ -264,8 +287,12 @@
 enum { I_X = 0, I_G1, I_WG1, I_WU1, I_WD1, I_GMIX, I_WIN, I_CW, I_CB, I_FW1, I_FB1, I_FW2, I_FB2, I_FW3, I_FB3, I_FWO, I_FREQ, I_SKIP, I_GHY, I_GAT, I_WOUT, I_G2, I_WG2, I_WU2, I_WD2, I_GFIN };
 
 __device__ __forceinline__ void p0_transpose_item(const float* W, int K, int N, bf16* WT, int k0, int n0, int drow0, LAS float* scr, int lane) {
-#pragma unroll 8
-    for (int i = 0; i < 32; ++i) { const int kk = 2 * i + (lane >> 5); scr[kk * 33 + (lane & 31)] = W[(size_t)(k0 + kk) * N + n0 + (lane & 31)]; }
+    float tv[32];
+    const float* wp = W + (size_t)(k0 + (lane >> 5)) * N + n0 + (lane & 31);
+#pragma unroll
+    for (int i = 0; i < 32; ++i) tv[i] = wp[(size_t)(2 * i) * N];
+#pragma unroll
+    for (int i = 0; i < 32; ++i) scr[(2 * i + (lane >> 5)) * 33 + (lane & 31)] = tv[i];
     LDS_WAIT();
     const int c = lane & 7;
 #pragma unroll
@@ -289,6 +316,13 @@
 #pragma unroll
     for (int j = 0; j < 4; ++j) { const f32x4 gv = gr[64 * j]; u32x2 w; w.x = cvt_pk_bf16(v[j].x * rstd * gv.x, v[j].y * rstd * gv.y); w.y = cvt_pk_bf16(v[j].z * rstd * gv.z, v[j].w * rstd * gv.w); o8[64 * j] = w; }
 }
+__device__ __forceinline__ void rms_row_to_f32_ss(const float* xrow, const float* g, float* orow, float ss, int lane) {
+    const f32x4* xr = (const f32x4*)xrow + lane; const f32x4* gr = (const f32x4*)g + lane;
+    const float rstd = 1.0f / sqrtf(ss * (1.f / D) + RMS_EPS);
+    f32x4* o = (f32x4*)orow + lane;
+#pragma unroll
+    for (int j = 0; j < 4; ++j) { const f32x4 gv = gr[64 * j]; o[64 * j] = xr[64 * j] * rstd * gv; }
+}
 __device__ __forceinline__ void rms_row_to_f32(const float* xrow, const float* g, float* orow, int lane) {
     const f32x4* xr = (const f32x4*)xrow + lane; const f32x4* gr = (const f32x4*)g + lane;
     f32x4 v[4]; float s = 0.f;
@@ -300,11 +334,11 @@
     for (int j = 0; j < 4; ++j) { const f32x4 gv = gr[64 * j]; o[64 * j] = v[j] * rstd * gv; }
 }
 
-__device__ __forceinline__ void filt_stage1(const Params& p, LAS unsigned char* lds, int tid) {
+__device__ __forceinline__ void filt_gen(const Params& p, LAS unsigned char* lds, int tid) {
     const int wave = tid >> 6, j = tid & 63;
     LAS float* zb = (LAS float*)lds + wave * 192; LAS float* ha = zb + 64; LAS float* hb = zb + 128;
-    LAS float* w1l = (LAS float*)(lds + 8192); LAS float* w2l = w1l + 33 * 64; LAS float* w3l = w2l + 64 * 64;
-    float* H3 = (float*)(p.ws + WS_H3);
+    LAS float* w1l = (LAS float*)(lds + 8192); LAS float* w2l = w1l + 33 * 64; LAS float* w3l = w2l + 64 * 64; LAS float* h3l = w3l + 64 * 64;
+    bf16* G = (bf16*)(p.ws + WS_G);
     for (int i = tid; i < 33 * 64; i += NWAVES * 64) w1l[i] = p.in[I_FW1][i];
     for (int i = tid; i < 64 * 64; i += NWAVES * 64) { w2l[i] = p.in[I_FW2][i]; w3l[i] = p.in[I_FW3][i]; }
     const float fq = p.in[I_FREQ][j], b1 = p.in[I_FB1][j], b2 = p.in[I_FB2][j], b3 = p.in[I_FB3][j];
@@ -327,33 +361,39 @@
         { float a = b3;
 #pragma unroll
           for (int i = 0; i < 64; ++i) a += hb[i] * w3l[i * 64 + j];
-          H3[pos * 64 + j] = sinf(fq * a); }
+          h3l[wave * 64 + j] = sinf(fq * a); }
         __syncthreads();
-    }
-}
-__device__ __forceinline__ void filt_stage2(const Params& p, LAS unsigned char* lds, int tid) {
-    LAS float* wl = (LAS float*)lds;
-    const float* H3 = (const float*)(p.ws + WS_H3); bf16* G = (bf16*)(p.ws + WS_G);
-    const int e = tid & 7, ps = tid >> 3;
-    for (int cb = blockIdx.x; cb < 256; cb += gridDim.x) {
-        const int col = 8 * cb + e, o = col >> 10, dir = (col >> 9) & 1, c = col & 511;
+        float acc[4][8];
+#pragma unroll
+        for (int q = 0; q < 4; ++q)
+#pragma unroll
+            for (int pp = 0; pp < 8; ++pp) acc[q][pp] = 0.f;
+        const float* wo = p.in[I_FWO] + tid;
+#pragma unroll 2
+        for (int j4 = 0; j4 < 16; ++j4) {
+            f32x4 hv[8];
+#pragma unroll
+            for (int pp = 0; pp < 8; ++pp) hv[pp] = *(const LAS f32x4*)(h3l + pp * 64 + 4 * j4);
+#pragma unroll
+            for (int q = 0; q < 4; ++q) { const float* wq = wo + (size_t)(4 * j4) * 2048 + 512 * q;
+                const float w0 = wq[0], w1 = wq[2048], w2 = wq[4096], w3 = wq[6144];
+#pragma unroll
+                for (int pp = 0; pp < 8; ++pp) acc[q][pp] += (hv[pp].x * w0 + hv[pp].y * w1) + (hv[pp].z * w2 + hv[pp].w * w3); }
+        }
+#pragma unroll
+        for (int q = 0; q < 4; ++q) { const int col = tid + 512 * q, o = col >> 10, dir = (col >> 9) & 1, c = col & 511;
+            const float ad = 3.0701134573253943f + (float)c * ((15.350567286626972f - 3.0701134573253943f) / 511.0f);
+            bf16* gp = G + (size_t)(c * 2 + o) * 4096;
+            float v[8];
+#pragma unroll
+            for (int pp = 0; pp < 8; ++pp) v[pp] = acc[q][pp] * expf(-((float)(base + pp) / 2047.0f) * ad);
+            if (dir == 0) { u32x4 w4; w4.x = cvt_pk_bf16(v[0], v[1]); w4.y = cvt_pk_bf16(v[2], v[3]); w4.z = cvt_pk_bf16(v[4], v[5]); w4.w = cvt_pk_bf16(v[6], v[7]); *(u32x4*)(gp + 2048 + base) = w4; }
+            else {
+#pragma unroll
+                for (int pp = 0; pp < 8; ++pp) { if (base + pp > 0) gp[2048 - base - pp] = (bf16)f2bf(v[pp]); else gp[0] = 0; } }
+        }
         __syncthreads();
-        wl[(tid & 7) * 64 + (tid >> 3)] = p.in[I_FWO][(size_t)(tid >> 3) * 2048 + 8 * cb + (tid & 7)];
-        __syncthreads();
-        const float ad = 3.0701134573253943f + (float)c * ((15.350567286626972f - 3.0701134573253943f) / 511.0f);
-        bf16* gp = G + (size_t)(c * 2 + o) * 4096;
-        const LAS f32x4* wv = (const LAS f32x4*)(wl + e * 64);
-#pragma unroll 1
-        for (int k = 0; k < 32; ++k) {
-            const int pos = 64 * k + ps; const f32x4* hr = (const f32x4*)(H3 + (size_t)pos * 64);
-            float acc = 0.f;
-#pragma unroll
-            for (int q = 0; q < 16; ++q) { const f32x4 hv = hr[q], w4 = wv[q]; acc += (hv.x * w4.x + hv.y * w4.y) + (hv.z * w4.z + hv.w * w4.w); }
-            const float val = acc * expf(-((float)pos / 2047.0f) * ad);
-            if (dir == 0) gp[2048 + pos] = (bf16)f2bf(val); else if (pos > 0) gp[2048 - pos] = (bf16)f2bf(val); else gp[0] = 0;
-        }
-    }
-    __syncthreads();
+    }
 }
 
 __device__ __forceinline__ float sconv(const bf16* row, int t, float w0, float w1, float w2, float bias) {
@@ -593,6 +633,42 @@
     for (int e = 0; e < 4; ++e) { int tk = kb + st * (8 * e + (lane >> 3)); tk = tk < 0 ? 0 : (tk > SEQ - 1 ? SEQ - 1 : tk);
         vv[e] = *(const u32x4*)(QKVb + (size_t)tk * NQKV + 1024 + h * 64 + (lane & 7) * 8); }
 }
+struct AttState { float m, lpart; f32x4 oacc[4]; };
+__device__ __forceinline__ void att_compute(AttState& S, LAS unsigned char* vl, int st, int kb, int tq, int lane, float slope2, const bf16x8 (&qf)[2], const bf16x8 (&kf)[2][2], const u32x4 (&vv)[4]) {
+    const int fr = lane & 15, fq = lane >> 4;
+    const float LOG2E = 1.4426950408889634f, NEG = -1e30f, sc2 = 0.125f * LOG2E;
+    f32x4 s[2];
+#pragma unroll
+    for (int ab = 0; ab < 2; ++ab) { s[ab] = (f32x4){0.f, 0.f, 0.f, 0.f};
+        s[ab] = __builtin_amdgcn_mfma_f32_16x16x32_bf16(kf[ab][0], qf[0], s[ab], 0, 0, 0);
+        s[ab] = __builtin_amdgcn_mfma_f32_16x16x32_bf16(kf[ab][1], qf[1], s[ab], 0, 0, 0); }
+#pragma unroll
+    for (int e = 0; e < 4; ++e) *(LAS u32x4*)(vl + (8 * e + (lane >> 3)) * ATT_VROW + (lane & 7) * 16) = vv[e];
+    float sv[8]; float mx = NEG;
+#pragma unroll
+    for (int ab = 0; ab < 2; ++ab)
+#pragma unroll
+        for (int r = 0; r < 4; ++r) { const int tk = kb + st * (16 * ab + 4 * fq + r); const int dl = tk - tq, adl = dl < 0 ? -dl : dl;
+            const bool valid = ((unsigned)tk < (unsigned)SEQ) && (adl <= 64 * st);
+            const float x = s[ab][r] * sc2 - slope2 * (float)adl; sv[ab * 4 + r] = valid ? x : NEG; mx = fmaxf(mx, sv[ab * 4 + r]); }
+    mx = fmaxf(mx, __shfl_xor(mx, 16)); mx = fmaxf(mx, __shfl_xor(mx, 32));
+    const float mnew = fmaxf(S.m, mx), alpha = __builtin_amdgcn_exp2f(S.m - mnew); S.m = mnew;
+    float pv[8], ps = 0.f;
+#pragma unroll
+    for (int i = 0; i < 8; ++i) { pv[i] = sv[i] > -1e29f ? __builtin_amdgcn_exp2f(sv[i] - mnew) : 0.f; ps += pv[i]; }
+    S.lpart = S.lpart * alpha + ps;
+#pragma unroll
+    for (int mt = 0; mt < 4; ++mt) S.oacc[mt] = S.oacc[mt] * alpha;
+    u32x4 pw; pw.x = cvt_pk_bf16(pv[0], pv[1]); pw.y = cvt_pk_bf16(pv[2], pv[3]); pw.z = cvt_pk_bf16(pv[4], pv[5]); pw.w = cvt_pk_bf16(pv[6], pv[7]);
+    const bf16x8 pb = __builtin_bit_cast(bf16x8, pw);
+    LDS_WAIT();
+    const LAS unsigned char* va = vl + (4 * fq + (fr >> 2)) * ATT_VROW + (fr & 3) * 8;
+#pragma unroll
+    for (int mt = 0; mt < 4; ++mt) { const s16x4 lo = vtr(va + mt * 32), hi = vtr(va + 16 * ATT_VROW + mt * 32);
+        const bf16x8 vf = (bf16x8){lo[0], lo[1], lo[2], lo[3], hi[0], hi[1], hi[2], hi[3]};
+        S.oacc[mt] = __builtin_amdgcn_mfma_f32_16x16x32_bf16(vf, pb, S.oacc[mt], 0, 0, 0); }
+    LDS_WAIT();
+}
 __device__ __forceinline__ void attn_item(const Params& p, LAS unsigned char* vl, int item, int lane) {
     const int rcls = item & 15, stile = (item >> 4) & 7, h = (item >> 7) & 7, b = item >> 10;
     const int fr = lane & 15, fq = lane >> 4;
@@ -600,59 +676,28 @@
     const int tq0 = 256 * stile + rcls, tq = tq0 + 16 * fr;
     bf16x8 qf[2];
     { const bf16* qp = QKVb + (size_t)tq * NQKV + h * 64 + 8 * fq; qf[0] = *(const bf16x8*)qp; qf[1] = *(const bf16x8*)(qp + 32); }
-    const float LOG2E = 1.4426950408889634f, NEG = -1e30f;
-    const float slope2 = __builtin_amdgcn_exp2f(-(float)(h + 1)) * LOG2E, sc2 = 0.125f * LOG2E;
-    float m = NEG, lpart = 0.f; f32x4 oacc[4];
-#pragma unroll
-    for (int mt = 0; mt < 4; ++mt) oacc[mt] = (f32x4){0.f, 0.f, 0.f, 0.f};
-    bf16x8 kf[2][2], kfn[2][2]; u32x4 vv[4], vvn[4];
-    int st, kb; att_pair_params(0, tq0, st, kb); att_load(QKVb, h, st, kb, lane, kf, vv);
-    for (int pi = 0; pi < ATT_NPAIR; ++pi) {
-        int stn = st, kbn = kb;
-        if (pi + 1 < ATT_NPAIR) { att_pair_params(pi + 1, tq0, stn, kbn); att_load(QKVb, h, stn, kbn, lane, kfn, vvn); }
-        f32x4 s[2];
-#pragma unroll
-        for (int ab = 0; ab < 2; ++ab) { s[ab] = (f32x4){0.f, 0.f, 0.f, 0.f};
-            s[ab] = __builtin_amdgcn_mfma_f32_16x16x32_bf16(kf[ab][0], qf[0], s[ab], 0, 0, 0);
-            s[ab] = __builtin_amdgcn_mfma_f32_16x16x32_bf16(kf[ab][1], qf[1], s[ab], 0, 0, 0); }
-        float sv[8]; float mx = NEG;
-#pragma unroll
-        for (int ab = 0; ab < 2; ++ab)
-#pragma unroll
-            for (int r = 0; r < 4; ++r) { const int tk = kb + st * (16 * ab + 4 * fq + r); const int dl = tk - tq, adl = dl < 0 ? -dl : dl;
-                const bool valid = ((unsigned)tk < (unsigned)SEQ) && (adl <= 64 * st);
-                const float x = s[ab][r] * sc2 - slope2 * (float)adl; sv[ab * 4 + r] = valid ? x : NEG; mx = fmaxf(mx, sv[ab * 4 + r]); }
-        mx = fmaxf(mx, __shfl_xor(mx, 16)); mx = fmaxf(mx, __shfl_xor(mx, 32));
-        const float mnew = fmaxf(m, mx), alpha = __builtin_amdgcn_exp2f(m - mnew); m = mnew;
-        float pv[8], ps = 0.f;
-#pragma unroll
-        for (int i = 0; i < 8; ++i) { pv[i] = sv[i] > -1e29f ? __builtin_amdgcn_exp2f(sv[i] - mnew) : 0.f; ps += pv[i]; }
-        lpart = lpart * alpha + ps;
-#pragma unroll
-        for (int mt = 0; mt < 4; ++mt) oacc[mt] = oacc[mt] * alpha;
-        u32x4 pw; pw.x = cvt_pk_bf16(pv[0], pv[1]); pw.y = cvt_pk_bf16(pv[2], pv[3]); pw.z = cvt_pk_bf16(pv[4], pv[5]); pw.w = cvt_pk_bf16(pv[6], pv[7]);
-        const bf16x8 pb = __builtin_bit_cast(bf16x8, pw);
-        asm volatile("" ::: "memory");
-#pragma unroll
-        for (int e = 0; e < 4; ++e) *(LAS u32x4*)(vl + (8 * e + (lane >> 3)) * ATT_VROW + (lane & 7) * 16) = vv[e];
-        LDS_WAIT();
-        const LAS unsigned char* va = vl + (4 * fq + (fr >> 2)) * ATT_VROW + (fr & 3) * 8;
-#pragma unroll
-        for (int mt = 0; mt < 4; ++mt) { const s16x4 lo = vtr(va + mt * 32), hi = vtr(va + 16 * ATT_VROW + mt * 32);
-            const bf16x8 vf = (bf16x8){lo[0], lo[1], lo[2], lo[3], hi[0], hi[1], hi[2], hi[3]};
-            oacc[mt] = __builtin_amdgcn_mfma_f32_16x16x32_bf16(vf, pb, oacc[mt], 0, 0, 0); }
-        LDS_WAIT();
-        st = stn; kb = kbn;
-#pragma unroll
-        for (int ab = 0; ab < 2; ++ab) { kf[ab][0] = kfn[ab][0]; kf[ab][1] = kfn[ab][1]; }
-#pragma unroll
-        for (int e = 0; e < 4; ++e) vv[e] = vvn[e];
-    }
-    float l = lpart; l += __shfl_xor(l, 16); l += __shfl_xor(l, 32);
+    const float slope2 = __builtin_amdgcn_exp2f(-(float)(h + 1)) * 1.4426950408889634f;
+    AttState S; S.m = -1e30f; S.lpart = 0.f;
+#pragma unroll
+    for (int mt = 0; mt < 4; ++mt) S.oacc[mt] = (f32x4){0.f, 0.f, 0.f, 0.f};
+    bf16x8 k0[2][2], k1[2][2], k2[2][2]; u32x4 v0[4], v1[4], v2[4];
+    int st, kb;
+#define ATT_LOAD(pi, kf, vv) do { att_pair_params((pi), tq0, st, kb); att_load(QKVb, h, st, kb, lane, kf, vv); } while (0)
+#define ATT_COMP(pi, kf, vv) do { att_pair_params((pi), tq0, st, kb); att_compute(S, vl, st, kb, tq, lane, slope2, qf, kf, vv); } while (0)
+    ATT_LOAD(0, k0, v0); ATT_LOAD(1, k1, v1);
+    for (int pi = 0; pi < 21; pi += 3) {
+        ATT_LOAD(pi + 2, k2, v2); ATT_COMP(pi, k0, v0);
+        ATT_LOAD(pi + 3, k0, v0); ATT_COMP(pi + 1, k1, v1);
+        ATT_LOAD(pi + 4, k1, v1); ATT_COMP(pi + 2, k2, v2);
+    }
+    ATT_COMP(21, k0, v0); ATT_COMP(22, k1, v1);
+#undef ATT_LOAD
+#undef ATT_COMP
+    float l = S.lpart; l += __shfl_xor(l, 16); l += __shfl_xor(l, 32);
     const float inv = 1.0f / l;
     bf16* yp = (bf16*)(p.ws + WS_YA) + (size_t)(b * SEQ + tq) * DH + h * 64 + 4 * fq;
 #pragma unroll
-    for (int mt = 0; mt < 4; ++mt) { u32x2 w; w.x = cvt_pk_bf16(oacc[mt][0] * inv, oacc[mt][1] * inv); w.y = cvt_pk_bf16(oacc[mt][2] * inv, oacc[mt][3] * inv); *(u32x2*)(yp + 16 * mt) = w; }
+    for (int mt = 0; mt < 4; ++mt) { u32x2 w; w.x = cvt_pk_bf16(S.oacc[mt][0] * inv, S.oacc[mt][1] * inv); w.y = cvt_pk_bf16(S.oacc[mt][2] * inv, S.oacc[mt][3] * inv); *(u32x2*)(yp + 16 * mt) = w; }
 }
 
 __device__ __forceinline__ void mixnorm_unit(const Params& p, LAS unsigned char* lds, int unit, int tid) {
@@ -707,6 +752,7 @@
     __syncthreads();
     bf16* W1A = (bf16*)(ws + WS_W1A); bf16* W1D = (bf16*)(ws + WS_W1D); bf16* WIN = (bf16*)(ws + WS_WIN); bf16* WOUT = (bf16*)(ws + WS_WOUT);
     bf16* W2A = (bf16*)(ws + WS_W2A); bf16* W2D = (bf16*)(ws + WS_W2D); bf16* XN = (bf16*)(ws + WS_XN); bf16* HB = (bf16*)(ws + WS_H);
+    float* SS = (float*)(ws + WS_SS);
     bf16* PT = (bf16*)(ws + WS_PT); bf16* QKV = (bf16*)(ws + WS_QKV); bf16* Y = (bf16*)(ws + WS_Y);
 
     {
@@ -726,60 +772,57 @@
             p0_transpose_mat(p.in[I_WOUT], D, D, WOUT, 0, r, scr, lane);
         }
         { const int ln = TID() & 63; for (int m = gw; m < M; m += NGW) rms_row_to_bf16(p.in[I_X] + (size_t)m * D, p.in[I_G1], XN + (size_t)m * D, ln); }
+        { float* ss = (float*)(ws + WS_SS); for (int i = bx * NWAVES * 64 + (int)threadIdx.x; i < 3 * M; i += G * NWAVES * 64) ss[i] = 0.f; }
         __syncthreads();
-        filt_stage1(p, lds, TID());
+        filt_gen(p, lds, TID());
     }
     grid.sync();
     const XcdBarrier bar = xcd_barrier_post(barw, MISC + 8);
-    filt_stage2(p, lds, TID());
     {
         pg8::Gemm g{XN, W1A, M, 2 * FF, D, nullptr, nullptr}; pg8::StaticOrder S; S.init(M, 2 * FF, G, bx);
-        pg8::EpiSwiglu E{HB, FF};
+        pg8::EpiSwiglu E{HB, FF, nullptr};
         pg8::gemm_phase<pg8::EpiSwiglu, pg8::StaticOrder, true, true>(lds, g, S, E);
     }
     xcd_barrier(bar);
     {
         pg8::Gemm g{HB, W1D, M, D, FF, nullptr, nullptr}; pg8::StaticOrder S; S.init(M, D, G, bx);
-        pg8::EpiResid E{p.in[I_X], p.out, D, 0.5f};
+        pg8::EpiResid E{p.in[I_X], p.out, D, 0.5f, XN, p.in[I_GMIX], SS};
         pg8::gemm_phase<pg8::EpiResid, pg8::StaticOrder, true, true>(lds, g, S, E);
     }
-    xcd_barrier(bar);
-    { const int ln = TID() & 63, gw = GW(); for (int m = gw; m < M; m += NGW) rms_row_to_bf16(p.out + (size_t)m * D, p.in[I_GMIX], XN + (size_t)m * D, ln); }
     xcd_barrier(bar);
     {
         pg8::Gemm g{WIN, XN, 0, 0, D, XN, WIN + (size_t)NQKV * D}; pg8::WinOrder S; S.init(G, bx);
-        pg8::EpiStore2 E{PT, M, QKV, NQKV};
+        pg8::EpiStore2 E{PT, M, QKV, NQKV, SS};
         pg8::gemm_phase<pg8::EpiStore2, pg8::WinOrder, true, true>(lds, g, S, E);
     }
     xcd_barrier(bar);
     { const int td = TID(); for (int c = bx; c < DH; c += G) conv_unit_mfma(p, lds, c, td); }
     __syncthreads();
-    { const int ln = TID() & 63, gw = GW(); for (int it = gw; it < 8192; it += NGW) attn_item(p, lds + WAVE() * ATT_WAVE_LDS, it, ln); }
+    { const int ln = TID() & 63, vb = (G % 8 == 0) ? (bx % 8) * (G / 8) + bx / 8 : bx, gwv = vb * NWAVES + WAVE();
+      for (int it = gwv; it < 8192; it += NGW) attn_item(p, lds + WAVE() * ATT_WAVE_LDS, it, ln); }
     xcd_barrier(bar);
     { const int td = TID(); for (int u = bx; u < M / 64; u += G) mixnorm_unit(p, lds, u, td); }
     __syncthreads();
     xcd_barrier(bar);
     {
         pg8::Gemm g{Y, WOUT, M, D, D, nullptr, nullptr}; pg8::StaticOrder S; S.init(M, D, G, bx);
-        pg8::EpiResid E{p.out, p.out, D, 1.0f};
+        pg8::EpiResid E{p.out, p.out, D, 1.0f, XN, p.in[I_G2], SS + M};
         pg8::gemm_phase<pg8::EpiResid, pg8::StaticOrder, true, true>(lds, g, S, E);
     }
-    xcd_barrier(bar);
-    { const int ln = TID() & 63, gw = GW(); for (int m = gw; m < M; m += NGW) rms_row_to_bf16(p.out + (size_t)m * D, p.in[I_G2], XN + (size_t)m * D, ln); }
     xcd_barrier(bar);
     {
         pg8::Gemm g{XN, W2A, M, 2 * FF, D, nullptr, nullptr}; pg8::StaticOrder S; S.init(M, 2 * FF, G, bx);
-        pg8::EpiSwiglu E{HB, FF};
+        pg8::EpiSwiglu E{HB, FF, SS + M};
         pg8::gemm_phase<pg8::EpiSwiglu, pg8::StaticOrder, true, true>(lds, g, S, E);
     }
     xcd_barrier(bar);
     {
         pg8::Gemm g{HB, W2D, M, D, FF, nullptr, nullptr}; pg8::StaticOrder S; S.init(M, D, G, bx);
-        pg8::EpiResid E{p.out, p.out, D, 0.5f};
+        pg8::EpiResid E{p.out, p.out, D, 0.5f, nullptr, nullptr, SS + 2 * M};
         pg8::gemm_phase<pg8::EpiResid, pg8::StaticOrder, true, true>(lds, g, S, E);
     }
     xcd_barrier(bar);
-    { const int ln = TID() & 63, gw = GW(); for (int m = gw; m < M; m += NGW) rms_row_to_f32(p.out + (size_t)m * D, p.in[I_GFIN], p.out + (size_t)m * D, ln); }
+    { const int ln = TID() & 63, gw = GW(); for (int m = gw; m < M; m += NGW) rms_row_to_f32_ss(p.out + (size_t)m * D, p.in[I_GFIN], p.out + (size_t)m * D, __hip_atomic_load(SS + 2 * M + m, __ATOMIC_RELAXED, __HIP_MEMORY_SCOPE_AGENT), ln); }
 }
 
 extern "C" void kernel_launch(void* const* d_in, const int* in_sizes, int n_in, void* d_out, int out_size, void* d_ws, size_t ws_size, hipStream_t stream) {
```

Result: faster. 1.088 ms (-2.8%).
